# Optimization experiments

Measured on AMD Instinct MI355X. Metric: run time of the kernel, lower is better.

The kernel has to match this reference:

```python
"""Hybrid diffusion / flow-matching backbone over latent tokens: DEPTH parallel-branch layers.

Inputs:
  x      (BATCH, SEQ, D_MODEL)      noisy latent tokens, raster order over a grid with GRID_W columns
  c      (BATCH, D_MODEL)           conditioning vector (timestep + pooled condition)
  ctx    (BATCH, CTX_LEN, D_MODEL)  context tokens (un-noised prefix of the same trunk)
  c_ctx  (D_MODEL,)                 learned constant conditioning vector for the context tokens
  plus stacked per-layer weights (leading axis DEPTH) and a final RMSNorm gain.
Output:
  (BATCH, SEQ, D_MODEL) latent stream after the final RMSNorm.

Each layer: adaLN-modulated RMSNorm -> ONE combined input projection whose columns are split among
(A) bidirectional RWKV-7 time mixing, (B) multi-head latent attention with decoupled 2-D rotary key,
(C) 2-D neighbourhood attention with learned relative-position bias, and per-channel branch gates;
each branch is projected to D_MODEL, merged by sigmoid gates, then one output projection; gated
residual add; adaLN-modulated RMSNorm -> squared-ReLU MLP; gated residual add.
"""
import jax, jax.numpy as jnp
from jax import lax

D_MODEL = 2048
BATCH = 1
SEQ = 8192
DEPTH = 4

GRID_W = 64
CTX_LEN = 256
RMS_EPS = 1e-6
N_BRANCH = 3
BRANCH_WIDTH = D_MODEL // 2

A_HEAD_DIM = 64
A_HEADS = BRANCH_WIDTH // A_HEAD_DIM
A_WIDTH = A_HEADS * A_HEAD_DIM
LORA_W = 96
LORA_A = 96
LORA_G = 256
GN_EPS = 64e-5
RWKV_COLS = 3 * A_WIDTH + 2 * LORA_W + 2 * LORA_A + LORA_G

QK_NOPE = 128
QK_ROPE = 64
V_DIM = 128
B_HEADS = BRANCH_WIDTH // V_DIM
Q_LORA = 448
KV_LORA = 128
MLA_COLS = Q_LORA + KV_LORA + QK_ROPE
MLA_SCALE = (QK_NOPE + QK_ROPE) ** -0.5
ROPE_BASE = 10000.0

C_HEAD_DIM = 64
C_HEADS = BRANCH_WIDTH // C_HEAD_DIM
C_WIDTH = C_HEADS * C_HEAD_DIM
WIN_ROWS = 8
WIN_COLS = 16
NA_COLS = 3 * C_WIDTH
NA_SCALE = C_HEAD_DIM ** -0.5

GATE_COLS = N_BRANCH * D_MODEL
IN_COLS = RWKV_COLS + MLA_COLS + NA_COLS + GATE_COLS
D_FF = 4 * D_MODEL
Q_BLOCK = 128


def split_cols(u, sizes):
    out, start = [], 0
    for s in sizes:
        out.append(u[..., start:start + s])
        start += s
    return out


def rms_norm(x, g):
    xf = x.astype(jnp.float32)
    y = xf * lax.rsqrt(jnp.mean(xf * xf, axis=-1, keepdims=True) + RMS_EPS)
    return (y * g.astype(jnp.float32)).astype(x.dtype)


def modulate(h, shift, scale):
    return h * (1.0 + scale) + shift


def sq_relu_mlp(h, w1, w2):
    return jnp.square(jax.nn.relu(h @ w1)) @ w2


def axial_angles(seq):
    t = jnp.arange(seq)
    row = (t // GRID_W).astype(jnp.float32)
    col = (t % GRID_W).astype(jnp.float32)
    n_freq = QK_ROPE // 4
    inv = ROPE_BASE ** (-jnp.arange(n_freq, dtype=jnp.float32) / n_freq)
    return row[:, None] * inv[None, :], col[:, None] * inv[None, :]


def rotate_half(x, ang):
    n = x.shape[-1] // 2
    cos, sin = jnp.cos(ang).astype(x.dtype), jnp.sin(ang).astype(x.dtype)
    x1, x2 = x[..., :n], x[..., n:]
    return jnp.concatenate([x1 * cos - x2 * sin, x1 * sin + x2 * cos], axis=-1)


def rope_2d(x, ang_row, ang_col):
    h = QK_ROPE // 2
    return jnp.concatenate([rotate_half(x[..., :h], ang_row), rotate_half(x[..., h:], ang_col)], axis=-1)


def blocked_attention(q, k, v, scale):
    B, Tq, H, dq = q.shape
    nb = Tq // Q_BLOCK
    qb = jnp.moveaxis(q.reshape(B, nb, Q_BLOCK, H, dq), 1, 0)

    def one_block(qi):
        s = jnp.einsum("bqhd,bkhd->bhqk", qi, k).astype(jnp.float32) * scale
        p = jax.nn.softmax(s, axis=-1).astype(v.dtype)
        return jnp.einsum("bhqk,bkhd->bqhd", p, v)

    o = lax.map(one_block, qb)
    return jnp.moveaxis(o, 0, 1).reshape(B, Tq, H * v.shape[-1])


def dw_conv3(u, w):
    up = jnp.pad(u, ((0, 0), (1, 1), (0, 0)))
    return w[0] * up[:, :-2] + w[1] * up[:, 1:-1] + w[2] * up[:, 2:]


def heads_a(t):
    return t.reshape(*t.shape[:-1], A_HEADS, A_HEAD_DIM)


def rwkv_prepare(u, lp):
    B, T, _ = u.shape
    f32 = jnp.float32
    u = dw_conv3(u, lp["rwkv_conv"])
    r, k, v, wd, ad, gd = split_cols(u, (A_WIDTH, A_WIDTH, A_WIDTH, 2 * LORA_W, 2 * LORA_A, LORA_G))
    wd = wd.reshape(B, T, 2, LORA_W)
    ad = ad.reshape(B, T, 2, LORA_A)
    z = (lp["rwkv_w0"] + jnp.einsum("btzl,zlc->btzc", jnp.tanh(wd), lp["rwkv_w_up"])).astype(f32)
    decay = jnp.exp(-jnp.exp(-jax.nn.softplus(-z) - 0.5))
    a = jax.nn.sigmoid((lp["rwkv_a0"] + jnp.einsum("btzl,zlc->btzc", ad, lp["rwkv_a_up"])).astype(f32))
    kf = k.astype(f32)
    kk = heads_a(kf * lp["rwkv_k_k"].astype(f32))
    kk = kk / jnp.maximum(jnp.sqrt(jnp.sum(kk * kk, axis=-1, keepdims=True)), 1e-12)
    k_dir = kf[:, :, None, :] * (1.0 + (a - 1.0) * lp["rwkv_k_a"].astype(f32))
    return {"r": heads_a(r.astype(f32)), "k": heads_a(k_dir), "v": heads_a(v.astype(f32)),
            "kk": kk, "w": heads_a(decay), "a": heads_a(a), "gd": gd}


def rwkv7_scan(s0, p, d, reverse, with_outputs):
    w, k, a = p["w"][:, :, d], p["k"][:, :, d], p["a"][:, :, d]
    kk, v = p["kk"], p["v"]
    xs = (w, k, v, kk, kk * a) + ((p["r"],) if with_outputs else ())
    xs = tuple(jnp.moveaxis(t, 1, 0) for t in xs)

    def step(S, inp):
        w_t, k_t, v_t, kk_t, b_t = inp[:5]
        sa = jnp.einsum("bhvk,bhk->bhv", S, kk_t)
        S = S * w_t[:, :, None, :] - sa[..., None] * b_t[:, :, None, :] + v_t[..., None] * k_t[:, :, None, :]
        y = jnp.einsum("bhvk,bhk->bhv", S, inp[5]) if with_outputs else None
        return S, y

    s_fin, ys = lax.scan(step, s0, xs, reverse=reverse)
    return s_fin, (jnp.moveaxis(ys, 0, 1) if with_outputs else None)


def rwkv_readout(y, p, lp):
    B, T = y.shape[:2]
    mu = jnp.mean(y, axis=-1, keepdims=True)
    var = jnp.mean(jnp.square(y - mu), axis=-1, keepdims=True)
    yn = ((y - mu) * lax.rsqrt(var + GN_EPS)).reshape(B, T, A_WIDTH) * lp["rwkv_ln_g"] + lp["rwkv_ln_b"]
    k_mean = 0.5 * (p["k"][:, :, 0] + p["k"][:, :, 1])
    bonus = (jnp.sum(p["r"] * k_mean * lp["rwkv_r_k"], axis=-1, keepdims=True) * p["v"]).reshape(B, T, A_WIDTH)
    g = jax.nn.sigmoid(p["gd"]) @ lp["rwkv_g_up"]
    return (yn + bonus) * g


def rwkv_mixer(u, u_c, lp, need_ctx_out):
    p, pc = rwkv_prepare(u, lp), rwkv_prepare(u_c, lp)
    s0 = jnp.zeros((u.shape[0], A_HEADS, A_HEAD_DIM, A_HEAD_DIM), jnp.float32)
    ys, ys_c = [], []
    for d, reverse in enumerate((False, True)):
        s_ctx, y_c = rwkv7_scan(s0, pc, d, reverse, need_ctx_out)
        _, y_l = rwkv7_scan(s_ctx, p, d, reverse, True)
        ys.append(y_l)
        ys_c.append(y_c)
    out = rwkv_readout(ys[0] + ys[1], p, lp).astype(u.dtype)
    out_c = rwkv_readout(ys_c[0] + ys_c[1], pc, lp).astype(u.dtype) if need_ctx_out else None
    return out, out_c


def mla_queries(u, lp, ang_row, ang_col, rotate):
    B, T, _ = u.shape
    q = (rms_norm(u[..., :Q_LORA], lp["mla_q_norm_g"]) @ lp["mla_w_uq"]).reshape(B, T, B_HEADS, QK_NOPE + QK_ROPE)
    if rotate:
        q = jnp.concatenate([q[..., :QK_NOPE], rope_2d(q[..., QK_NOPE:], ang_row[:, None], ang_col[:, None])], axis=-1)
    return q


def mla_keys(u, lp, ang_row, ang_col, rotate):
    B, T, _ = u.shape
    _, kvd, kr = split_cols(u, (Q_LORA, KV_LORA, QK_ROPE))
    kv = (rms_norm(kvd, lp["mla_kv_norm_g"]) @ lp["mla_w_ukv"]).reshape(B, T, B_HEADS, QK_NOPE + V_DIM)
    k_pe = rope_2d(kr, ang_row, ang_col) if rotate else kr
    k = jnp.concatenate([kv[..., :QK_NOPE], jnp.broadcast_to(k_pe[:, :, None, :], (B, T, B_HEADS, QK_ROPE))], axis=-1)
    return k, kv[..., QK_NOPE:]


def mla_mixer(u, u_c, lp, ang_row, ang_col, need_ctx_out):
    k_c, v_c = mla_keys(u_c, lp, None, None, False)
    k_l, v_l = mla_keys(u, lp, ang_row, ang_col, True)
    q_l = mla_queries(u, lp, ang_row, ang_col, True)
    k_all = jnp.concatenate([k_c, k_l], axis=1)
    v_all = jnp.concatenate([v_c, v_l], axis=1)
    out = blocked_attention(q_l, k_all, v_all, MLA_SCALE)
    out_c = blocked_attention(mla_queries(u_c, lp, None, None, False), k_c, v_c, MLA_SCALE) if need_ctx_out else None
    return out, out_c


def na_mixer(u, u_c, rpb, need_ctx_out):
    B, T, _ = u.shape
    L = u_c.shape[1]
    rows = T // GRID_W
    wr = min(WIN_ROWS, rows)
    q, k, v = [t.reshape(B, rows, GRID_W, C_HEADS, C_HEAD_DIM) for t in split_cols(u, (C_WIDTH,) * 3)]
    qc, kc, vc = [t.reshape(B, L, C_HEADS, C_HEAD_DIM) for t in split_cols(u_c, (C_WIDTH,) * 3)]
    cols = jnp.arange(GRID_W)
    col_idx = jnp.clip(cols - WIN_COLS // 2, 0, GRID_W - WIN_COLS)[:, None] + jnp.arange(WIN_COLS)
    rpb_cols = rpb[:, :, col_idx - cols[:, None] + WIN_COLS - 1]
    n_win = wr * WIN_COLS

    def one_row(i):
        r0 = jnp.clip(i - wr // 2, 0, rows - wr)
        q_i = lax.dynamic_index_in_dim(q, i, axis=1, keepdims=False)
        k_win = lax.dynamic_slice_in_dim(k, r0, wr, axis=1)[:, :, col_idx]
        v_win = lax.dynamic_slice_in_dim(v, r0, wr, axis=1)[:, :, col_idx]
        bias = jnp.take(rpb_cols, r0 + jnp.arange(wr) - i + WIN_ROWS - 1, axis=1)
        s_win = (jnp.einsum("bqhd,brqchd->bhqrc", q_i, k_win).astype(jnp.float32) * NA_SCALE
                 + jnp.transpose(bias, (0, 2, 1, 3))[None].astype(jnp.float32))
        s_ctx = jnp.einsum("bqhd,bkhd->bhqk", q_i, kc).astype(jnp.float32) * NA_SCALE
        s = jnp.concatenate([s_win.reshape(B, C_HEADS, GRID_W, n_win), s_ctx], axis=-1)
        p = jax.nn.softmax(s, axis=-1).astype(v.dtype)
        p_win = p[..., :n_win].reshape(B, C_HEADS, GRID_W, wr, WIN_COLS)
        return (jnp.einsum("bhqrc,brqchd->bqhd", p_win, v_win)
                + jnp.einsum("bhqk,bkhd->bqhd", p[..., n_win:], vc))

    o = lax.map(one_row, jnp.arange(rows))
    out = jnp.moveaxis(o, 0, 1).reshape(B, T, C_WIDTH)
    out_c = blocked_attention(qc, kc, vc, NA_SCALE) if need_ctx_out else None
    return out, out_c


def merge_branches(ys, ug, w_branch, w_out):
    gates = jax.nn.sigmoid(ug.astype(jnp.float32)).astype(ug.dtype)
    merged = gates[..., :D_MODEL] * (ys[0] @ w_branch[0])
    for i in range(1, N_BRANCH):
        merged = merged + gates[..., i * D_MODEL:(i + 1) * D_MODEL] * (ys[i] @ w_branch[i])
    return merged @ w_out


def token_mixers(h, hc, lp, ang_row, ang_col, need_ctx_out):
    sizes = (RWKV_COLS, MLA_COLS, NA_COLS, GATE_COLS)
    ua, ub, uc, ug = split_cols(h @ lp["w_in"], sizes)
    ua_c, ub_c, uc_c, ug_c = split_cols(hc @ lp["w_in"], sizes)
    ya, ya_c = rwkv_mixer(ua, ua_c, lp, need_ctx_out)
    yb, yb_c = mla_mixer(ub, ub_c, lp, ang_row, ang_col, need_ctx_out)
    yc, yc_c = na_mixer(uc, uc_c, lp["na_rpb"], need_ctx_out)
    out = merge_branches((ya, yb, yc), ug, lp["w_branch"], lp["w_out"])
    out_c = merge_branches((ya_c, yb_c, yc_c), ug_c, lp["w_branch"], lp["w_out"]) if need_ctx_out else None
    return out, out_c


def trunk_layer(x, xc, mod_lat, mod_ctx, lp, ang_row, ang_col, need_ctx_out):
    sh_a, sc_a, g_a, sh_m, sc_m, g_m = jnp.split(mod_lat, 6, axis=-1)
    csh_a, csc_a, cg_a, csh_m, csc_m, cg_m = jnp.split(mod_ctx, 6, axis=-1)
    h = modulate(rms_norm(x, lp["norm_mix_g"]), sh_a, sc_a)
    hc = modulate(rms_norm(xc, lp["norm_mix_g"]), csh_a, csc_a)
    mix, mix_c = token_mixers(h, hc, lp, ang_row, ang_col, need_ctx_out)
    x = x + g_a * mix
    x = x + g_m * sq_relu_mlp(modulate(rms_norm(x, lp["norm_mlp_g"]), sh_m, sc_m), lp["mlp_w1"], lp["mlp_w2"])
    if not need_ctx_out:
        return x, None
    xc = xc + cg_a * mix_c
    xc = xc + cg_m * sq_relu_mlp(modulate(rms_norm(xc, lp["norm_mlp_g"]), csh_m, csc_m), lp["mlp_w1"], lp["mlp_w2"])
    return x, xc


def setup_inputs(seed: int = 0) -> dict:
    key = jax.random.key(seed)
    ks = iter(jax.random.split(key, 40))

    def nrm(shape, scale):
        return scale * jax.random.normal(next(ks), shape, jnp.float32)

    L = DEPTH
    return {
        "x": nrm((BATCH, SEQ, D_MODEL), 1.0),
        "c": nrm((BATCH, D_MODEL), 1.0),
        "ctx": nrm((BATCH, CTX_LEN, D_MODEL), 1.0),
        "c_ctx": nrm((D_MODEL,), 1.0),
        "ada_w": nrm((L, D_MODEL, 6 * D_MODEL), 0.5 * D_MODEL ** -0.5),
        "ada_b": nrm((L, 6 * D_MODEL), 0.02),
        "norm_mix_g": 1.0 + nrm((L, D_MODEL), 0.05),
        "norm_mlp_g": 1.0 + nrm((L, D_MODEL), 0.05),
        "w_in": nrm((L, D_MODEL, IN_COLS), D_MODEL ** -0.5),
        "rwkv_conv": jnp.array([0.25, 0.5, 0.25], jnp.float32)[None, :, None] + nrm((L, 3, RWKV_COLS), 0.05),
        "rwkv_w0": -2.5 + nrm((L, 2, A_WIDTH), 1.5),
        "rwkv_w_up": nrm((L, 2, LORA_W, A_WIDTH), 0.5 * LORA_W ** -0.5),
        "rwkv_a0": nrm((L, 2, A_WIDTH), 0.5),
        "rwkv_a_up": nrm((L, 2, LORA_A, A_WIDTH), 0.5 * LORA_A ** -0.5),
        "rwkv_g_up": nrm((L, LORA_G, A_WIDTH), LORA_G ** -0.5),
        "rwkv_k_k": 0.85 + nrm((L, A_WIDTH), 0.05),
        "rwkv_k_a": 1.0 + nrm((L, A_WIDTH), 0.05),
        "rwkv_r_k": nrm((L, A_HEADS, A_HEAD_DIM), 0.1),
        "rwkv_ln_g": 1.0 + nrm((L, A_WIDTH), 0.05),
        "rwkv_ln_b": nrm((L, A_WIDTH), 0.02),
        "mla_q_norm_g": 1.0 + nrm((L, Q_LORA), 0.05),
        "mla_w_uq": nrm((L, Q_LORA, B_HEADS * (QK_NOPE + QK_ROPE)), Q_LORA ** -0.5),
        "mla_kv_norm_g": 1.0 + nrm((L, KV_LORA), 0.05),
        "mla_w_ukv": nrm((L, KV_LORA, B_HEADS * (QK_NOPE + V_DIM)), KV_LORA ** -0.5),
        "na_rpb": nrm((L, C_HEADS, 2 * WIN_ROWS - 1, 2 * WIN_COLS - 1), 0.1),
        "w_branch": nrm((L, N_BRANCH, BRANCH_WIDTH, D_MODEL), BRANCH_WIDTH ** -0.5),
        "w_out": nrm((L, D_MODEL, D_MODEL), D_MODEL ** -0.5),
        "mlp_w1": nrm((L, D_MODEL, D_FF), D_MODEL ** -0.5),
        "mlp_w2": nrm((L, D_FF, D_MODEL), D_FF ** -0.5),
        "final_norm_g": 1.0 + nrm((D_MODEL,), 0.05),
    }


def reference(x, c, ctx, c_ctx, ada_w, ada_b, norm_mix_g, norm_mlp_g, w_in, rwkv_conv, rwkv_w0, rwkv_w_up,
              rwkv_a0, rwkv_a_up, rwkv_g_up, rwkv_k_k, rwkv_k_a, rwkv_r_k, rwkv_ln_g, rwkv_ln_b,
              mla_q_norm_g, mla_w_uq, mla_kv_norm_g, mla_w_ukv, na_rpb, w_branch, w_out, mlp_w1, mlp_w2,
              final_norm_g):
    ang_row, ang_col = axial_angles(x.shape[1])
    s_lat = jax.nn.silu(c)
    s_ctx = jax.nn.silu(c_ctx)
    xc = ctx
    for l in range(DEPTH):
        lp = {
            "norm_mix_g": norm_mix_g[l], "norm_mlp_g": norm_mlp_g[l], "w_in": w_in[l],
            "rwkv_conv": rwkv_conv[l], "rwkv_w0": rwkv_w0[l], "rwkv_w_up": rwkv_w_up[l],
            "rwkv_a0": rwkv_a0[l], "rwkv_a_up": rwkv_a_up[l], "rwkv_g_up": rwkv_g_up[l],
            "rwkv_k_k": rwkv_k_k[l], "rwkv_k_a": rwkv_k_a[l], "rwkv_r_k": rwkv_r_k[l],
            "rwkv_ln_g": rwkv_ln_g[l], "rwkv_ln_b": rwkv_ln_b[l],
            "mla_q_norm_g": mla_q_norm_g[l], "mla_w_uq": mla_w_uq[l],
            "mla_kv_norm_g": mla_kv_norm_g[l], "mla_w_ukv": mla_w_ukv[l],
            "na_rpb": na_rpb[l], "w_branch": w_branch[l], "w_out": w_out[l],
            "mlp_w1": mlp_w1[l], "mlp_w2": mlp_w2[l],
        }
        mod_lat = (s_lat @ ada_w[l] + ada_b[l])[:, None, :]
        mod_ctx = s_ctx @ ada_w[l] + ada_b[l]
        x, xc = trunk_layer(x, xc, mod_lat, mod_ctx, lp, ang_row, ang_col, need_ctx_out=(l < DEPTH - 1))
    return rms_norm(x, final_norm_g)
```

## Files before the change

kernel.hip:

```cpp
#include <hip/hip_runtime.h>
#include <cstdio>
#include <cstdint>

#define LAS __attribute__((address_space(3)))
typedef unsigned short bf16_t;
typedef short bf16x8 __attribute__((ext_vector_type(8)));
typedef short bf16x4 __attribute__((ext_vector_type(4)));
typedef float f32x4 __attribute__((ext_vector_type(4)));
typedef float f32x2 __attribute__((ext_vector_type(2)));
typedef unsigned u32x4 __attribute__((ext_vector_type(4)));
typedef unsigned u32x2 __attribute__((ext_vector_type(2)));

constexpr int D = 2048, SEQ = 8192, CTXL = 256, MROWS = SEQ + CTXL, DEPTH = 4, GRIDW = 64;
constexpr int IN_COLS = 13568, RWKV_COLS = 3712, MLA_OFF = 3712, NA_OFF = 4352, GATE_OFF = 7424, DFF = 8192;
constexpr int AW = 1024;
constexpr int QLORA = 448, KVLORA = 128, QKROPE = 64, QKNOPE = 128, VDIM = 128, BHEADS = 8, QHD = 192;
constexpr float RMS_EPS = 1e-6f, GN_EPS = 64e-5f;
constexpr float LOG2E = 1.4426950408889634f;

constexpr size_t al256(size_t x) { return (x + 255) & ~(size_t)255; }
constexpr size_t WS_CTL = 0;
constexpr size_t CTL_BYTES = 65536;
constexpr size_t WS_MOD = WS_CTL + CTL_BYTES;
constexpr size_t WS_LBIAS = al256(WS_MOD + (size_t)DEPTH * 2 * 6 * D * 4);
constexpr size_t WS_ROPE = al256(WS_LBIAS + (size_t)DEPTH * 5 * AW * 4);
constexpr size_t WS_X = al256(WS_ROPE + (size_t)SEQ * 32 * 2 * 4);
constexpr size_t WS_H = al256(WS_X + (size_t)MROWS * D * 4);
constexpr size_t WS_U = al256(WS_H + (size_t)MROWS * D * 2);
constexpr size_t WS_WIN = al256(WS_U + (size_t)MROWS * IN_COLS * 2);
constexpr size_t WS_W1 = al256(WS_WIN + (size_t)DEPTH * IN_COLS * D * 2);
constexpr size_t WS_W2 = al256(WS_W1 + (size_t)DEPTH * DFF * D * 2);
constexpr size_t WS_WB = al256(WS_W2 + (size_t)DEPTH * DFF * D * 2);
constexpr size_t WS_WO = al256(WS_WB + (size_t)DEPTH * D * 3072 * 2);
constexpr size_t WS_WUQ = al256(WS_WO + (size_t)DEPTH * D * D * 2);
constexpr size_t WS_WUKV = al256(WS_WUQ + (size_t)DEPTH * 1536 * 512 * 2);
constexpr size_t WS_WLORA = al256(WS_WUKV + (size_t)DEPTH * 2048 * 256 * 2);
constexpr size_t WS_RF = al256(WS_WLORA + (size_t)DEPTH * 5120 * 256 * 2);
constexpr size_t WS_KF = al256(WS_RF + (size_t)MROWS * AW * 4);
constexpr size_t WS_VF = al256(WS_KF + (size_t)MROWS * AW * 4);
constexpr size_t WS_WD = al256(WS_VF + (size_t)MROWS * AW * 4);
constexpr size_t WS_AD = al256(WS_WD + (size_t)2 * MROWS * AW * 4);
constexpr size_t WS_G = al256(WS_AD + (size_t)2 * MROWS * AW * 4);
constexpr size_t WS_Y = al256(WS_G + (size_t)MROWS * AW * 4);
constexpr size_t WS_LA = al256(WS_Y + (size_t)2 * MROWS * AW * 4);
constexpr size_t WS_QL = al256(WS_LA + (size_t)MROWS * 1280 * 2);
constexpr size_t WS_KVL = al256(WS_QL + (size_t)MROWS * 512 * 2);
constexpr size_t WS_KPE = al256(WS_KVL + (size_t)MROWS * 256 * 2);
constexpr size_t WS_Q = WS_KPE;
constexpr size_t WS_KC = al256(WS_Q + (size_t)MROWS * 1536 * 2);
constexpr size_t WS_VC = al256(WS_KC + (size_t)MROWS * 1536 * 2);
constexpr size_t WS_YCAT = al256(WS_VC + (size_t)MROWS * 1024 * 2);
constexpr size_t WS_MRG = WS_RF;
constexpr size_t WS_MRGB = al256(WS_YCAT + (size_t)MROWS * 3072 * 2);
constexpr size_t WS_MN = al256(WS_MRGB + (size_t)MROWS * D * 2);
constexpr size_t WS_RY = al256(WS_MN + (size_t)4224 * 2 * 4096 * 4);
constexpr size_t WS_SC = al256(WS_RY + (size_t)4224 * 4096 * 2);
constexpr size_t WS_CSCR = al256(WS_SC + (size_t)4224 * 4096 * 2);
constexpr size_t WS_PM = WS_MN;
constexpr size_t WS_PO = WS_PM + (size_t)12 * CTXL * D * 4;
constexpr size_t WS_P2 = WS_PO + (size_t)8 * CTXL * D * 4;
static_assert(WS_P2 + (size_t)32 * CTXL * D * 4 <= WS_RY, "partial slabs must fit the MN buffer");
constexpr size_t WS_END = al256(WS_CSCR + (size_t)64 * 65536 * 2);
static_assert(WS_KF == WS_RF + (size_t)MROWS * AW * 4, "MRG alias needs r|k contiguous");

constexpr int LDS_BYTES = 147456;
constexpr int LDS_BAR_OFF = LDS_BYTES - 16;
constexpr int NTHREADS = 512;

typedef __bf16 bf16x2n __attribute__((ext_vector_type(2)));
__device__ __forceinline__ unsigned cvt_pk_bf16(float lo, float hi) { return __builtin_bit_cast(unsigned, __builtin_convertvector((f32x2){lo, hi}, bf16x2n)); }
__device__ __forceinline__ bf16_t f2bf(float f) { return __builtin_bit_cast(bf16_t, (__bf16)f); }
__device__ __forceinline__ float bf2f(bf16_t h) { return __uint_as_float(((unsigned)h) << 16); }
__device__ __forceinline__ float bflo(unsigned w) { return __uint_as_float(w << 16); }
__device__ __forceinline__ float bfhi(unsigned w) { return __uint_as_float(w & 0xFFFF0000u); }
__device__ __forceinline__ float sigmoidf_(float x) { return __builtin_amdgcn_rcpf(1.0f + __expf(-x)); }
__device__ __forceinline__ void unpack8(const u32x4 w, float (&f)[8]) { f[0] = bflo(w.x); f[1] = bfhi(w.x); f[2] = bflo(w.y); f[3] = bfhi(w.y); f[4] = bflo(w.z); f[5] = bfhi(w.z); f[6] = bflo(w.w); f[7] = bfhi(w.w); }
__device__ __forceinline__ u32x4 pack8(const float (&f)[8]) { u32x4 w; w.x = cvt_pk_bf16(f[0], f[1]); w.y = cvt_pk_bf16(f[2], f[3]); w.z = cvt_pk_bf16(f[4], f[5]); w.w = cvt_pk_bf16(f[6], f[7]); return w; }

__device__ __forceinline__ void lds_barrier() { asm volatile("s_waitcnt lgkmcnt(0)\n\ts_barrier" ::: "memory"); }
__device__ __forceinline__ f32x4 zero4v() { f32x4 z = (f32x4){0.f, 0.f, 0.f, 0.f}; asm volatile("" : "+v"(z)); return z; }
__device__ __forceinline__ float shx(float v, int m, int lane) { return __int_as_float(__builtin_amdgcn_ds_bpermute((lane ^ m) << 2, __float_as_int(v))); }
__device__ __forceinline__ float rows_max(float x) {
    const auto r = __builtin_amdgcn_permlane16_swap(__float_as_uint(x), __float_as_uint(x), false, false); x = fmaxf(__uint_as_float(r[0]), __uint_as_float(r[1]));
    const auto q = __builtin_amdgcn_permlane32_swap(__float_as_uint(x), __float_as_uint(x), false, false); return fmaxf(__uint_as_float(q[0]), __uint_as_float(q[1]));
}
__device__ __forceinline__ float rows_sum(float x) {
    const auto r = __builtin_amdgcn_permlane16_swap(__float_as_uint(x), __float_as_uint(x), false, false); x = __uint_as_float(r[0]) + __uint_as_float(r[1]);
    const auto q = __builtin_amdgcn_permlane32_swap(__float_as_uint(x), __float_as_uint(x), false, false); return __uint_as_float(q[0]) + __uint_as_float(q[1]);
}
__device__ __forceinline__ float wave_sum(float x, int  ) {
    x += __int_as_float(__builtin_amdgcn_update_dpp(0, __float_as_int(x), 0xB1, 0xF, 0xF, true));
    x += __int_as_float(__builtin_amdgcn_update_dpp(0, __float_as_int(x), 0x4E, 0xF, 0xF, true));
    x += __int_as_float(__builtin_amdgcn_update_dpp(0, __float_as_int(x), 0x141, 0xF, 0xF, true));
    x += __int_as_float(__builtin_amdgcn_update_dpp(0, __float_as_int(x), 0x140, 0xF, 0xF, true));
    const int xi = __float_as_int(x);
    return (__int_as_float(__builtin_amdgcn_readlane(xi, 0)) + __int_as_float(__builtin_amdgcn_readlane(xi, 16))) +
           (__int_as_float(__builtin_amdgcn_readlane(xi, 32)) + __int_as_float(__builtin_amdgcn_readlane(xi, 48)));
}

#define XB_TMO      128
#define XB_XCNT(j)  (256  + 64 * (j))
#define XB_XSUB(j)  (1280 + 64 * (j))
#define XB_XGEN(j)  (2304 + 64 * (j))
#define XB_TOP      3328
#define XB_TOPGEN   3392
#define XCD_BAR_WORDS 3456
#define XB_SPIN_CAP (1u << 22)

__device__ __forceinline__ unsigned xb_ld(unsigned* p)              { return __hip_atomic_load(p, __ATOMIC_RELAXED, __HIP_MEMORY_SCOPE_AGENT); }
__device__ __forceinline__ unsigned xb_add(unsigned* p, unsigned v) { return __hip_atomic_fetch_add(p, v, __ATOMIC_RELAXED, __HIP_MEMORY_SCOPE_AGENT); }
__device__ __forceinline__ unsigned xb_xcc_id() { return (unsigned)__builtin_amdgcn_s_getreg((3 << 11) | 20) & 0xFu; }
#define XB_SPIN(cond, bar) do { unsigned _sp = 0; while (cond) { __builtin_amdgcn_s_sleep(1); \
    if ((++_sp & 255u) == 0u) { if (xb_ld(&(bar)[XB_TMO])) break; if (_sp > XB_SPIN_CAP) { atomicAdd(&(bar)[XB_TMO], 1u); break; } } } } while (0)

struct XcdBarrier { unsigned* bar; unsigned x; volatile LAS unsigned* st; };

__device__ __forceinline__ XcdBarrier xcd_barrier_post(unsigned* bar, volatile LAS unsigned* st) {
    XcdBarrier b; b.bar = bar; b.x = xb_xcc_id(); b.st = st;
    if (threadIdx.x == 0) (void)xb_add(&bar[XB_XCNT(b.x)], 1u);
    return b;
}
__device__ __forceinline__ void xcd_barrier_complete(unsigned* bar, unsigned x, unsigned& nloc, unsigned& nx) {
    const unsigned G = gridDim.x * gridDim.y * gridDim.z;
    unsigned sum, cnt, mine, sp = 0u;
    for (;;) {
        sum = 0u; cnt = 0u; mine = 0u;
#pragma unroll
        for (unsigned j = 0; j < 16; ++j) { const unsigned c = xb_ld(&bar[XB_XCNT(j)]); sum += c; cnt += (c > 0u) ? 1u : 0u; mine = (j == x) ? c : mine; }
        if (sum == G) break;
        __builtin_amdgcn_s_sleep(1);
        if ((++sp & 255u) == 0u) { if (xb_ld(&bar[XB_TMO])) break; if (sp > XB_SPIN_CAP) { atomicAdd(&bar[XB_TMO], 1u); break; } }
    }
    nloc = mine > 0u ? mine : 1u; nx = cnt > 0u ? cnt : 1u;
}
__device__ __forceinline__ void xcd_barrier(const XcdBarrier& b) {
    asm volatile("s_waitcnt vmcnt(0)" ::: "memory");
    __syncthreads();
    if (threadIdx.x == 0) {
        unsigned* bar = b.bar;
        __builtin_amdgcn_s_waitcnt(0);
        unsigned nloc = b.st[0], nx = b.st[1];
        if (nloc == 0u) { xcd_barrier_complete(bar, b.x, nloc, nx); b.st[0] = nloc; b.st[1] = nx; }
        const unsigned old = xb_add(&bar[XB_XSUB(b.x)], 1u);
        const unsigned gen = old / nloc;
        if (old + 1u == (gen + 1u) * nloc) {
            __builtin_amdgcn_fence(__ATOMIC_RELEASE, "agent");
            asm volatile("s_waitcnt vmcnt(0)" ::: "memory");
            const unsigned og = xb_add(&bar[XB_TOP], 1u);
            const unsigned tg = og / nx;
            if (og + 1u == (tg + 1u) * nx) xb_add(&bar[XB_TOPGEN], 1u);
            else XB_SPIN(xb_ld(&bar[XB_TOPGEN]) == tg, bar);
            __builtin_amdgcn_fence(__ATOMIC_ACQUIRE, "agent");
            xb_add(&bar[XB_XGEN(b.x)], 1u);
            asm volatile("s_waitcnt vmcnt(0)" ::: "memory");
        } else {
            XB_SPIN(xb_ld(&bar[XB_XGEN(b.x)]) == gen, bar);
            __builtin_amdgcn_fence(__ATOMIC_ACQUIRE, "agent");
            asm volatile("s_waitcnt vmcnt(0)" ::: "memory");
        }
    }
    __syncthreads();
}

namespace pg8 {
constexpr int BM = 256, BK = 64, HALF = 128, HTB = HALF * BK * 2, STAGE_BYTES = 8 * HTB, NXCD = 8, WGM = 4;
__host__ __device__ __forceinline__ int lds_byte(int r, int c) { const int st = (r >> 4) * 2 + (c >> 5), rr = r & 15, cc = c & 31, ob = rr * 64 + cc * 2; return st * 1024 + (ob ^ (((ob >> 9) & 1) << 5)); }
__host__ __device__ __forceinline__ void stage_rc(int b, int& R, int& C) { const int st = b / 1024, sb = b % 1024, swz = sb ^ (((sb >> 9) & 1) << 5); R = (st >> 1) * 16 + swz / 64; C = (st & 1) * 32 + (swz % 64) / 2; }
__host__ __device__ __forceinline__ int perm32(int rho) { const int n = rho >> 4, i = rho & 15; return 8 * (i >> 2) + 4 * n + (i & 3); }

struct Unit { int pm, pn; };
struct Gemm { const bf16_t* A; const bf16_t* Bt; int M, N, K, lda, ldb;
    long pstepA = -1, pstepB = -1, qstepB = 0; };

struct StaticOrder {
    int nM, nN, nwg, G, c;
    __device__ __forceinline__ void init(int M, int N, int G_, int c_) { nM = M / BM; nN = N / BM; nwg = nM * nN; G = G_; c = c_; }
    __device__ __forceinline__ bool next(int i, Unit& u) const {
        const long L = (long)i * G + c; if (L >= nwg) return false;
        int wgid = (int)L; { const int q = nwg / NXCD, r = nwg % NXCD, xcd = wgid % NXCD, off = wgid / NXCD; wgid = (xcd < r ? xcd * (q + 1) : r * (q + 1) + (xcd - r) * q) + off; }
        const int nig = WGM * nN, gid = wgid / nig, fm = gid * WGM, gsz = (nM - fm) < WGM ? (nM - fm) : WGM;
        u.pm = fm + ((wgid % nig) % gsz); u.pn = (wgid % nig) / gsz; return true;
    }
};

struct LoraOrder {
    int G, c;
    __device__ __forceinline__ void init(int G_, int c_) { G = G_; c = c_; }
    __device__ __forceinline__ bool next(int i, Unit& u) const {
        const int L = i * G + c; if (L >= 5 * 132) return false;
        const int grp = L / 132, r = L - grp * 132;
        u.pm = grp * (MROWS / 256) + (r % (MROWS / 256)); u.pn = grp * 4 + r / (MROWS / 256); return true;
    }
};

template <class Epi, class Sched, int MIDK = 0, bool ALIGN_EPI = true>
__device__ __forceinline__ void gemm_phase(LAS unsigned char* lds, const Gemm g, const Sched& S, const Epi& E, const int tid) {
    const int wid = __builtin_amdgcn_readfirstlane(tid >> 6), lane = tid & 63, wr = wid >> 2, wc = wid & 3, fr = lane & 15, fq = lane >> 4;
    int nt = g.K / BK; asm volatile("" : "+s"(nt));
    unsigned voffA[2], voffB[2];
#pragma unroll
    for (int i = 0; i < 2; ++i) { int R, C; stage_rc(tid * 16 + i * 8192, R, C); const int Rb = Epi::PERM ? ((R & ~31) + perm32(R & 31)) : R;
        voffA[i] = (unsigned)(R * g.lda + C) * 2u; voffB[i] = (unsigned)(Rb * g.ldb + C) * 2u; }
    const size_t kstep = (size_t)(BK * 2);
    const size_t hstepA = (size_t)HALF * g.lda * 2, hstepB = (size_t)HALF * g.ldb * 2;
    const size_t tstepA = g.pstepA < 0 ? 2 * hstepA : (size_t)g.pstepA, tstepB = g.pstepB < 0 ? 2 * hstepB : (size_t)g.pstepB, qB = (size_t)g.qstepB;
    const unsigned ldsw = (unsigned)wid * 1024u;
    const int aoff = lds_byte(wr * 64 + fr, fq * 8), boff = lds_byte(wc * 32 + fr, fq * 8);
#define PG8_SA(b, h) (((b) * 2 + (h)) * HTB)
#define PG8_SB(b, h) ((4 + (b) * 2 + (h)) * HTB)
#define PG8_STAGE(bufoff, gbase, voff) do { _Pragma("unroll") for (int _i = 0; _i < 2; ++_i) \
        __builtin_amdgcn_global_load_lds((const unsigned*)((const char*)(gbase) + (voff)[_i]), (LAS unsigned*)(lds + (bufoff) + ldsw + _i * 8192), 16, 0, 0); } while (0)
#define PG8_LDA(dst, b, h) do { _Pragma("unroll") for (int m = 0; m < 4; ++m) _Pragma("unroll") for (int k = 0; k < 2; ++k) dst[m][k] = *(const LAS bf16x8*)(lds + PG8_SA(b, h) + aoff + m * 2048 + k * 1024); } while (0)
#define PG8_LDB(dst, b, h) do { _Pragma("unroll") for (int n = 0; n < 2; ++n) _Pragma("unroll") for (int k = 0; k < 2; ++k) dst[n][k] = *(const LAS bf16x8*)(lds + PG8_SB(b, h) + boff + n * 2048 + k * 1024); } while (0)
#define PG8_MMA(ai, bj, At, Bt) do { __builtin_amdgcn_s_setprio(1); _Pragma("unroll") for (int m = 0; m < 4; ++m) _Pragma("unroll") for (int n = 0; n < 2; ++n) _Pragma("unroll") for (int k = 0; k < 2; ++k) \
        acc[ai][bj][m][n] = __builtin_amdgcn_mfma_f32_16x16x32_bf16(Bt[n][k], At[m][k], acc[ai][bj][m][n], 0, 0, 0); __builtin_amdgcn_s_setprio(0); } while (0)
#define PG8_WAIT_V(n) asm volatile("s_waitcnt vmcnt(" #n ")" ::: "memory")
#define PG8_WAIT_L(n) asm volatile("s_waitcnt lgkmcnt(" #n ")" ::: "memory")
#define PG8_BAR __builtin_amdgcn_s_barrier()
#define PG8_SCHED __builtin_amdgcn_sched_barrier(0)
    Unit cur, nxt; int ui = 0;
    if (!S.next(0, cur)) return;
    f32x4 acc[2][2][4][2];
#pragma unroll
    for (int a = 0; a < 2; ++a)
#pragma unroll
        for (int b = 0; b < 2; ++b)
#pragma unroll
            for (int m = 0; m < 4; ++m)
#pragma unroll
                for (int n = 0; n < 2; ++n) acc[a][b][m][n] = zero4v();
    bf16x8 At[4][2], B0[2][2], B1[2][2];
    const char* cA = (const char*)g.A + (size_t)cur.pm * tstepA; const char* cB = (const char*)g.Bt + (size_t)cur.pn * tstepB + (size_t)cur.pm * qB;
    PG8_STAGE(PG8_SB(0, 0), cB, voffB); PG8_STAGE(PG8_SB(0, 1), cB + hstepB, voffB); PG8_STAGE(PG8_SA(0, 0), cA, voffA); PG8_STAGE(PG8_SA(0, 1), cA + hstepA, voffA);
    if (wr == 1) PG8_BAR;
    PG8_WAIT_V(2); PG8_BAR;
    PG8_STAGE(PG8_SB(1, 0), cB + kstep, voffB); PG8_STAGE(PG8_SA(1, 0), cA + kstep, voffA); PG8_STAGE(PG8_SB(1, 1), cB + hstepB + kstep, voffB);
    PG8_WAIT_V(6); PG8_BAR;
    for (;;) {
        const bool has_next = S.next(ui + 1, nxt);
        const char* nA = has_next ? (const char*)g.A + (size_t)nxt.pm * tstepA : cA; const char* nB = has_next ? (const char*)g.Bt + (size_t)nxt.pn * tstepB + (size_t)nxt.pm * qB : cB;
        for (int t = 0; t < nt; t += 2) {
            const bool last = (t == nt - 2);
            const char* a1 = cA + (size_t)(t + 1) * kstep;
            const char* a2 = last ? nA : cA + (size_t)(t + 2) * kstep; const char* b2 = last ? nB : cB + (size_t)(t + 2) * kstep;
            const char* a3 = a2 + kstep; const char* b3 = b2 + kstep;
            PG8_LDB(B0, 0, 0); PG8_LDB(B1, 0, 1); PG8_SCHED; PG8_LDA(At, 0, 0); PG8_STAGE(PG8_SA(1, 1), a1 + hstepA, voffA);
            PG8_WAIT_V(8); PG8_WAIT_L(0); PG8_BAR; PG8_MMA(0, 0, At, B0); PG8_MMA(0, 1, At, B1); PG8_BAR; PG8_SCHED;
            PG8_LDA(At, 0, 1); PG8_STAGE(PG8_SB(0, 0), b2, voffB); PG8_STAGE(PG8_SB(0, 1), b2 + hstepB, voffB); PG8_STAGE(PG8_SA(0, 0), a2, voffA);
            PG8_WAIT_V(8); PG8_WAIT_L(0); PG8_BAR; PG8_MMA(1, 0, At, B0); PG8_MMA(1, 1, At, B1); PG8_BAR; PG8_SCHED;
            PG8_LDB(B0, 1, 0); PG8_LDB(B1, 1, 1); PG8_SCHED; PG8_LDA(At, 1, 0); PG8_STAGE(PG8_SA(0, 1), a2 + hstepA, voffA);
            PG8_WAIT_V(8); PG8_WAIT_L(0); PG8_BAR; PG8_MMA(0, 0, At, B0); PG8_MMA(0, 1, At, B1); PG8_BAR; PG8_SCHED;
            PG8_LDA(At, 1, 1); PG8_STAGE(PG8_SB(1, 0), b3, voffB); PG8_STAGE(PG8_SB(1, 1), b3 + hstepB, voffB); PG8_STAGE(PG8_SA(1, 0), a3, voffA);
            PG8_WAIT_V(8); PG8_WAIT_L(0); PG8_BAR; PG8_MMA(1, 0, At, B0); PG8_MMA(1, 1, At, B1); PG8_BAR; PG8_SCHED;
            if constexpr (MIDK > 0) { if (((t + 2) % MIDK) == 0 && t + 2 < nt) { int ln_; asm volatile("v_mbcnt_lo_u32_b32 %0, -1, 0\n\tv_mbcnt_hi_u32_b32 %0, -1, %0" : "=v"(ln_)); E.mid(acc, cur, (t + 2) / MIDK - 1, wr, wc, ln_ & 15, ln_ >> 4); } }
        }
        if constexpr (ALIGN_EPI) { if (wr == 0) PG8_BAR; }
        { int ln_; asm volatile("v_mbcnt_lo_u32_b32 %0, -1, 0\n\tv_mbcnt_hi_u32_b32 %0, -1, %0" : "=v"(ln_)); E(acc, cur, wr, wc, ln_ & 15, ln_ >> 4); }
        if (!has_next) break;
#pragma unroll
        for (int a = 0; a < 2; ++a)
#pragma unroll
            for (int b = 0; b < 2; ++b)
#pragma unroll
                for (int m = 0; m < 4; ++m)
#pragma unroll
                    for (int n = 0; n < 2; ++n) acc[a][b][m][n] = zero4v();
        cur = nxt; cA = nA; cB = nB; ++ui;
        if constexpr (ALIGN_EPI) { if (wr == 1) PG8_BAR; }
    }
    PG8_WAIT_V(0);
    if constexpr (!ALIGN_EPI) { if (wr == 0) PG8_BAR; }
    PG8_BAR;
#undef PG8_SA
#undef PG8_SB
#undef PG8_STAGE
#undef PG8_LDA
#undef PG8_LDB
#undef PG8_MMA
#undef PG8_WAIT_V
#undef PG8_WAIT_L
#undef PG8_BAR
#undef PG8_SCHED
}

template <int ACT  > struct EpiBf16 {
    static constexpr bool PERM = true;
    bf16_t* O; int ldc;
    __device__ __forceinline__ void operator()(const f32x4 (&acc)[2][2][4][2], const Unit& u, int wr, int wc, int fr, int fq) const {
        const int row0 = u.pm * BM + wr * 64 + fr, col0 = u.pn * BM + wc * 32 + 8 * fq;
#pragma unroll
        for (int ai = 0; ai < 2; ++ai)
#pragma unroll
            for (int m = 0; m < 4; ++m) { bf16_t* rowp = O + (size_t)(row0 + ai * HALF + m * 16) * ldc + col0;
#pragma unroll
                for (int bj = 0; bj < 2; ++bj) { f32x4 v0 = acc[ai][bj][m][0], v1 = acc[ai][bj][m][1];
                    if (ACT == 1) {
#pragma unroll
                        for (int j = 0; j < 4; ++j) { const float a = fmaxf(v0[j], 0.f), b = fmaxf(v1[j], 0.f); v0[j] = a * a; v1[j] = b * b; } }
                    u32x4 w; w.x = cvt_pk_bf16(v0[0], v0[1]); w.y = cvt_pk_bf16(v0[2], v0[3]); w.z = cvt_pk_bf16(v1[0], v1[1]); w.w = cvt_pk_bf16(v1[2], v1[3]);
                    *(u32x4*)(rowp + bj * HALF) = w; } }
    }
};

struct EpiKV {
    static constexpr bool PERM = true;
    bf16_t* KC; bf16_t* VC;
    __device__ __forceinline__ void operator()(const f32x4 (&acc)[2][2][4][2], const Unit& u, int wr, int wc, int fr, int fq) const {
        const int row0 = u.pm * BM + wr * 64 + fr, c0 = wc * 32 + 8 * fq;
#pragma unroll
        for (int ai = 0; ai < 2; ++ai)
#pragma unroll
            for (int m = 0; m < 4; ++m) { const size_t row = (size_t)(row0 + ai * HALF + m * 16);
#pragma unroll
                for (int bj = 0; bj < 2; ++bj) { const f32x4 v0 = acc[ai][bj][m][0], v1 = acc[ai][bj][m][1];
                    u32x4 w; w.x = cvt_pk_bf16(v0[0], v0[1]); w.y = cvt_pk_bf16(v0[2], v0[3]); w.z = cvt_pk_bf16(v1[0], v1[1]); w.w = cvt_pk_bf16(v1[2], v1[3]);
                    bf16_t* dst = (bj == 0) ? KC + row * 1536 + u.pn * 192 + c0 : VC + row * 1024 + u.pn * 128 + c0;
                    *(u32x4*)dst = w; } }
    }
};

struct EpiLora {
    static constexpr bool PERM = false;
    float* Z; const float* bias;
    __device__ __forceinline__ void operator()(const f32x4 (&acc)[2][2][4][2], const Unit& u, int wr, int wc, int fr, int fq) const {
        const int grp = u.pn >> 2;
        const int row0 = (u.pm - grp * (MROWS / 256)) * BM + wr * 64 + fr, col0 = (u.pn & 3) * BM + wc * 32 + 4 * fq;
        float* base = Z + (size_t)grp * MROWS * AW; const float* bp = bias + grp * AW + col0;
        f32x4 bv[2][2];
#pragma unroll
        for (int bj = 0; bj < 2; ++bj)
#pragma unroll
            for (int n = 0; n < 2; ++n) bv[bj][n] = *(const f32x4*)(bp + bj * HALF + n * 16);
#pragma unroll
        for (int ai = 0; ai < 2; ++ai)
#pragma unroll
            for (int m = 0; m < 4; ++m) { float* rowp = base + (size_t)(row0 + ai * HALF + m * 16) * AW + col0;
#pragma unroll
                for (int bj = 0; bj < 2; ++bj)
#pragma unroll
                    for (int n = 0; n < 2; ++n) *(f32x4*)(rowp + bj * HALF + n * 16) = acc[ai][bj][m][n] + bv[bj][n]; }
    }
};

struct EpiMerge {
    static constexpr bool PERM = true;
    bf16_t* Mb; const bf16_t* Ug;
    __device__ __forceinline__ void mid(f32x4 (&acc)[2][2][4][2], const Unit& u, int seg, int wr, int wc, int fr, int fq) const {
        const int row0 = u.pm * BM + wr * 64 + fr, col0 = u.pn * BM + wc * 32 + 8 * fq;
#pragma unroll
        for (int ai = 0; ai < 2; ++ai) {
            u32x4 ga[4][2], gb[4][2];
#pragma unroll
            for (int m = 0; m < 4; ++m) { const bf16_t* gp = Ug + (size_t)(row0 + ai * HALF + m * 16) * IN_COLS + seg * 2048 + col0;
#pragma unroll
                for (int bj = 0; bj < 2; ++bj) { ga[m][bj] = *(const u32x4*)(gp + bj * HALF); gb[m][bj] = *(const u32x4*)(gp + 2048 + bj * HALF); } }
            asm volatile("" ::: "memory");
#pragma unroll
            for (int m = 0; m < 4; ++m)
#pragma unroll
                for (int bj = 0; bj < 2; ++bj) {
                    float a[8], b[8]; unpack8(ga[m][bj], a); unpack8(gb[m][bj], b);
#pragma unroll
                    for (int e = 0; e < 8; ++e) { const float ea = __expf(-fminf(fmaxf(a[e], -30.f), 30.f)), eb = __expf(-fminf(fmaxf(b[e], -30.f), 30.f));
                        const float ratio = (1.0f + eb) * __builtin_amdgcn_rcpf(1.0f + ea);
                        acc[ai][bj][m][e >> 2][e & 3] *= ratio; }
                }
        }
    }
    __device__ __forceinline__ void operator()(const f32x4 (&acc)[2][2][4][2], const Unit& u, int wr, int wc, int fr, int fq) const {
        const int row0 = u.pm * BM + wr * 64 + fr, col0 = u.pn * BM + wc * 32 + 8 * fq;
#pragma unroll
        for (int ai = 0; ai < 2; ++ai) {
            u32x4 gq_[4][2];
#pragma unroll
            for (int m = 0; m < 4; ++m)
#pragma unroll
                for (int bj = 0; bj < 2; ++bj) gq_[m][bj] = *(const u32x4*)(Ug + (size_t)(row0 + ai * HALF + m * 16) * IN_COLS + 4096 + col0 + bj * HALF);
            asm volatile("" ::: "memory");
#pragma unroll
            for (int m = 0; m < 4; ++m) { const size_t row = (size_t)(row0 + ai * HALF + m * 16);
#pragma unroll
                for (int bj = 0; bj < 2; ++bj) { const int col = col0 + bj * HALF;
                    float gq[8]; unpack8(gq_[m][bj], gq);
                    f32x4 v0 = acc[ai][bj][m][0], v1 = acc[ai][bj][m][1];
#pragma unroll
                    for (int e = 0; e < 4; ++e) { v0[e] *= sigmoidf_(gq[e]); v1[e] *= sigmoidf_(gq[4 + e]); }
                    u32x4 w; w.x = cvt_pk_bf16(v0[0], v0[1]); w.y = cvt_pk_bf16(v0[2], v0[3]); w.z = cvt_pk_bf16(v1[0], v1[1]); w.w = cvt_pk_bf16(v1[2], v1[3]);
                    *(u32x4*)(Mb + row * D + col) = w; } }
        }
    }
};

struct EpiResid {
    static constexpr bool PERM = false;
    float* X; const float* gl; const float* gc;
    __device__ __forceinline__ void operator()(const f32x4 (&acc)[2][2][4][2], const Unit& u, int wr, int wc, int fr, int fq) const {
        const int row0 = u.pm * BM + wr * 64 + fr, col0 = u.pn * BM + wc * 32 + 4 * fq;
        const float* gate = (u.pm * BM < SEQ) ? gl : gc;
        f32x4 gv[2][2];
#pragma unroll
        for (int bj = 0; bj < 2; ++bj)
#pragma unroll
            for (int n = 0; n < 2; ++n) gv[bj][n] = *(const f32x4*)(gate + col0 + bj * HALF + n * 16);
#pragma unroll
        for (int ai = 0; ai < 2; ++ai) {
            f32x4 xv[4][2][2];
#pragma unroll
            for (int m = 0; m < 4; ++m)
#pragma unroll
                for (int bj = 0; bj < 2; ++bj)
#pragma unroll
                    for (int n = 0; n < 2; ++n) xv[m][bj][n] = *(const f32x4*)(X + (size_t)(row0 + ai * HALF + m * 16) * D + col0 + bj * HALF + n * 16);
            asm volatile("" ::: "memory");
#pragma unroll
            for (int m = 0; m < 4; ++m)
#pragma unroll
                for (int bj = 0; bj < 2; ++bj)
#pragma unroll
                    for (int n = 0; n < 2; ++n) *(f32x4*)(X + (size_t)(row0 + ai * HALF + m * 16) * D + col0 + bj * HALF + n * 16) = xv[m][bj][n] + acc[ai][bj][m][n] * gv[bj][n];
            asm volatile("" ::: "memory");
        }
    }
};

template <int GATE> struct EpiPartial {
    static constexpr bool PERM = false;
    float* P; const float* gate; const bf16_t* Ugc;
    __device__ __forceinline__ void operator()(const f32x4 (&acc)[2][2][4][2], const Unit& u, int wr, int wc, int fr, int fq) const {
        const int row0 = wr * 64 + fr, col0 = u.pn * BM + wc * 32 + 4 * fq;
        float* base = P + (size_t)u.pm * CTXL * D;
#pragma unroll
        for (int ai = 0; ai < 2; ++ai)
#pragma unroll
            for (int m = 0; m < 4; ++m) { const int row = row0 + ai * HALF + m * 16;
#pragma unroll
                for (int bj = 0; bj < 2; ++bj)
#pragma unroll
                    for (int n = 0; n < 2; ++n) { const int col = col0 + bj * HALF + n * 16;
                        f32x4 gv;
                        if (GATE == 0) gv = *(const f32x4*)(gate + col);
                        else { const u32x2 gw = *(const u32x2*)(Ugc + (size_t)row * IN_COLS + u.pm * 2048 + col);
                            gv[0] = sigmoidf_(bflo(gw.x)); gv[1] = sigmoidf_(bfhi(gw.x)); gv[2] = sigmoidf_(bflo(gw.y)); gv[3] = sigmoidf_(bfhi(gw.y)); }
                        *(f32x4*)(base + (size_t)row * D + col) = acc[ai][bj][m][n] * gv; } }
    }
};
}

struct Args { const float* in[30]; float* out; unsigned char* ws; int ph_lo, ph_hi, flags, pad_; };
enum { I_X = 0, I_C, I_CTX, I_CCTX, I_ADAW, I_ADAB, I_NMIXG, I_NMLPG, I_WIN, I_CONV, I_W0, I_WUP, I_A0, I_AUP, I_GUP, I_KK, I_KA, I_RK, I_LNG, I_LNB,
       I_QNG, I_WUQ, I_KVNG, I_WUKV, I_RPB, I_WBR, I_WOUT, I_W1, I_W2, I_FNG };

struct Frame {
    LAS unsigned char* lds; int tid, lane, wave, bid, nb;
    const float* const* in; unsigned char* ws; float* out;
};

struct TJob { const float* src; bf16_t* dst; int K, Kpad, N, ldd; };

__device__ __forceinline__ TJob make_job(const Frame& F, int l, int j) {
    TJob t; unsigned char* ws = F.ws;
    switch (j) {
    case 0: t.src = F.in[I_WIN] + (size_t)l * D * IN_COLS; t.dst = (bf16_t*)(ws + WS_WIN) + (size_t)l * IN_COLS * D; t.K = D; t.Kpad = D; t.N = IN_COLS; t.ldd = D; break;
    case 1: t.src = F.in[I_W1] + (size_t)l * D * DFF; t.dst = (bf16_t*)(ws + WS_W1) + (size_t)l * DFF * D; t.K = D; t.Kpad = D; t.N = DFF; t.ldd = D; break;
    case 2: t.src = F.in[I_W2] + (size_t)l * DFF * D; t.dst = (bf16_t*)(ws + WS_W2) + (size_t)l * D * DFF; t.K = DFF; t.Kpad = DFF; t.N = D; t.ldd = DFF; break;
    case 3: case 4: case 5: t.src = F.in[I_WBR] + ((size_t)l * 3 + (j - 3)) * 1024 * D; t.dst = (bf16_t*)(ws + WS_WB) + (size_t)l * D * 3072 + (j - 3) * 1024; t.K = 1024; t.Kpad = 1024; t.N = D; t.ldd = 3072; break;
    case 6: t.src = F.in[I_WOUT] + (size_t)l * D * D; t.dst = (bf16_t*)(ws + WS_WO) + (size_t)l * D * D; t.K = D; t.Kpad = D; t.N = D; t.ldd = D; break;
    case 7: t.src = F.in[I_WUQ] + (size_t)l * QLORA * 1536; t.dst = (bf16_t*)(ws + WS_WUQ) + (size_t)l * 1536 * 512; t.K = QLORA; t.Kpad = 512; t.N = 1536; t.ldd = 512; break;
    case 8: t.src = F.in[I_WUKV] + (size_t)l * KVLORA * 2048; t.dst = (bf16_t*)(ws + WS_WUKV) + (size_t)l * 2048 * 256; t.K = KVLORA; t.Kpad = 256; t.N = 2048; t.ldd = 256; break;
    case 9: case 10: t.src = F.in[I_WUP] + ((size_t)l * 2 + (j - 9)) * 96 * AW; t.dst = (bf16_t*)(ws + WS_WLORA) + ((size_t)l * 5 + (j - 9)) * 1024 * 256; t.K = 96; t.Kpad = 256; t.N = AW; t.ldd = 256; break;
    case 11: case 12: t.src = F.in[I_AUP] + ((size_t)l * 2 + (j - 11)) * 96 * AW; t.dst = (bf16_t*)(ws + WS_WLORA) + ((size_t)l * 5 + 2 + (j - 11)) * 1024 * 256; t.K = 96; t.Kpad = 256; t.N = AW; t.ldd = 256; break;
    default: t.src = F.in[I_GUP] + (size_t)l * 256 * AW; t.dst = (bf16_t*)(ws + WS_WLORA) + ((size_t)l * 5 + 4) * 1024 * 256; t.K = 256; t.Kpad = 256; t.N = AW; t.ldd = 256; break;
    }
    return t;
}

__device__ __forceinline__ void transpose_job(const Frame& F, const TJob& J, int rot) {
    LAS float* tile = (LAS float*)F.lds;
    const int ntk = J.Kpad / 128, ntn = J.N / 64, ntiles = ntk * ntn;
    const int kr = F.tid >> 4, c4 = (F.tid & 15) * 4;
    const int sn = F.tid >> 3, k16 = (F.tid & 7) * 16;
    int start = F.bid - rot; if (start < 0) start += F.nb;
    f32x4 nx[4];
#define TJ_LOAD(ti_) do { const int tk_ = (ti_) / ntn, tn_ = (ti_) % ntn; \
        _Pragma("unroll") for (int it = 0; it < 4; ++it) { const int k = tk_ * 128 + kr + 32 * it; nx[it] = zero4v(); \
            if (k < J.K) nx[it] = *(const f32x4*)(J.src + (size_t)k * J.N + tn_ * 64 + c4); } } while (0)
    if (start < ntiles) TJ_LOAD(start);
    for (int ti = start; ti < ntiles; ti += F.nb) {
        const int tk = ti / ntn, tn = ti % ntn;
        f32x4 v[4];
#pragma unroll
        for (int it = 0; it < 4; ++it) v[it] = nx[it];
        if (ti + F.nb < ntiles) TJ_LOAD(ti + F.nb);
#pragma unroll
        for (int it = 0; it < 4; ++it) { LAS float* tp = tile + (kr + 32 * it) * 65 + c4; tp[0] = v[it][0]; tp[1] = v[it][1]; tp[2] = v[it][2]; tp[3] = v[it][3]; }
        lds_barrier();
        float e[16];
#pragma unroll
        for (int j = 0; j < 16; ++j) e[j] = tile[(k16 + j) * 65 + sn];
        u32x4 w0, w1; w0.x = cvt_pk_bf16(e[0], e[1]); w0.y = cvt_pk_bf16(e[2], e[3]); w0.z = cvt_pk_bf16(e[4], e[5]); w0.w = cvt_pk_bf16(e[6], e[7]);
        w1.x = cvt_pk_bf16(e[8], e[9]); w1.y = cvt_pk_bf16(e[10], e[11]); w1.z = cvt_pk_bf16(e[12], e[13]); w1.w = cvt_pk_bf16(e[14], e[15]);
        bf16_t* dp = J.dst + (size_t)(tn * 64 + sn) * J.ldd + tk * 128 + k16;
        *(u32x4*)dp = w0; *(u32x4*)(dp + 8) = w1;
        lds_barrier();
    }
#undef TJ_LOAD
}

__device__ __forceinline__ void p0_prologue(const Frame& F) {
    unsigned char* ws = F.ws;
    int rot = 0;
    for (int l = 0; l < DEPTH; ++l)
        for (int j = 0; j < 14; ++j) { const TJob J = make_job(F, l, j); transpose_job(F, J, rot); rot = (rot + ((J.Kpad / 128) * (J.N / 64)) % F.nb) % F.nb; }
    {
        LAS float* sv = (LAS float*)F.lds;
        LAS float* red = (LAS float*)(F.lds + 16384);
        for (int i = F.tid; i < 2 * D; i += NTHREADS) { const float x = (i < D) ? F.in[I_C][i] : F.in[I_CCTX][i - D]; sv[i] = x * sigmoidf_(x); }
        __syncthreads();
        const int cg = F.tid & 15, ks = F.tid >> 4;
        for (int u = F.bid; u < DEPTH * 192; u += F.nb) {
            const int l = u / 192, cb = (u % 192) * 64;
            const float* wp = F.in[I_ADAW] + (size_t)l * D * (6 * D) + cb + cg * 4;
            f32x4 a0 = zero4v(), a1 = a0;
#pragma unroll 4
            for (int k = ks; k < D; k += 32) { const f32x4 w = *(const f32x4*)(wp + (size_t)k * (6 * D)); a0 += w * sv[k]; a1 += w * sv[D + k]; }
            LAS float* rp = red + (ks * 16 + cg) * 8;
#pragma unroll
            for (int j = 0; j < 4; ++j) { rp[j] = a0[j]; rp[4 + j] = a1[j]; }
            __syncthreads();
            if (F.tid < 128) {
                const int g2 = F.tid >> 3, e = F.tid & 7; float s = 0.f;
#pragma unroll 8
                for (int q = 0; q < 32; ++q) s += red[(q * 16 + g2) * 8 + e];
                const int col = cb + g2 * 4 + (e & 3), sidx = e >> 2;
                ((float*)(ws + WS_MOD))[((size_t)l * 2 + sidx) * (6 * D) + col] = s + F.in[I_ADAB][(size_t)l * (6 * D) + col];
            }
            __syncthreads();
        }
    }
    {
        float* rt = (float*)(ws + WS_ROPE);
        for (int i = F.bid * NTHREADS + F.tid; i < SEQ * 32; i += F.nb * NTHREADS) {
            const int t = i >> 5, j = i & 31;
            const float inv = powf(10000.0f, -(float)(j & 15) / 16.0f);
            const float pos = (j < 16) ? (float)(t / GRIDW) : (float)(t % GRIDW);
            const float ang = pos * inv;
            rt[2 * i] = cosf(ang); rt[2 * i + 1] = sinf(ang);
        }
    }
    {
        float* lb = (float*)(ws + WS_LBIAS);
        for (int i = F.bid * NTHREADS + F.tid; i < DEPTH * 5 * AW; i += F.nb * NTHREADS) { const int l = i / (5 * AW), r = i % (5 * AW), grp = r / AW, c = r % AW;
            lb[i] = grp < 2 ? F.in[I_W0][((size_t)l * 2 + grp) * AW + c] : (grp < 4 ? F.in[I_A0][((size_t)l * 2 + grp - 2) * AW + c] : 0.f); }
        f32x4* X = (f32x4*)(ws + WS_X);
        const f32x4* x = (const f32x4*)F.in[I_X]; const f32x4* cx = (const f32x4*)F.in[I_CTX];
        const size_t n1 = (size_t)SEQ * D / 4, n2 = (size_t)CTXL * D / 4;
        for (size_t i = (size_t)F.bid * NTHREADS + F.tid; i < n1 + n2; i += (size_t)F.nb * NTHREADS) X[i] = (i < n1) ? x[i] : cx[i - n1];
        u32x4* z = (u32x4*)(ws + WS_LA); const size_t nz = (WS_KPE - WS_LA) / 16;
        for (size_t i = (size_t)F.bid * NTHREADS + F.tid; i < nz; i += (size_t)F.nb * NTHREADS) z[i] = __builtin_bit_cast(u32x4, zero4v());
    }
}

__device__ __forceinline__ void norm_phase(const Frame& F, int l, int which, const float* parts, int nparts) {
    float* X = (float*)(F.ws + WS_X); bf16_t* H = (bf16_t*)(F.ws + WS_H);
    const float* g = F.in[which ? I_NMLPG : I_NMIXG] + (size_t)l * D;
    const float* mod = (const float*)(F.ws + WS_MOD) + (size_t)l * 2 * 6 * D;
    f32x4 ga[8], sh[8];
#pragma unroll
    for (int i = 0; i < 8; ++i) { const int c = i * 256 + F.lane * 4; const float* m = mod + which * 3 * D;
        ga[i] = *(const f32x4*)(g + c) * (*(const f32x4*)(m + D + c) + 1.0f); sh[i] = *(const f32x4*)(m + c); }
    bool ctxp = false;
    const int row0 = F.bid * 8 + F.wave, rstep = F.nb * 8;
    f32x4 nx[8];
    if (row0 < MROWS) {
#pragma unroll
        for (int i = 0; i < 8; ++i) nx[i] = *(const f32x4*)(X + (size_t)row0 * D + i * 256 + F.lane * 4);
    }
    for (int row = row0; row < MROWS; row += rstep) {
        float* xr = X + (size_t)row * D;
        f32x4 v[8]; float ss = 0.f;
#pragma unroll
        for (int i = 0; i < 8; ++i) v[i] = nx[i];
        if (row + rstep < MROWS) {
#pragma unroll
            for (int i = 0; i < 8; ++i) nx[i] = *(const f32x4*)(xr + (size_t)rstep * D + i * 256 + F.lane * 4);
        }
        if (row >= SEQ) {
            if (!ctxp) { ctxp = true; const float* m = mod + 6 * D + which * 3 * D;
#pragma unroll
                for (int i = 0; i < 8; ++i) { const int c = i * 256 + F.lane * 4; ga[i] = *(const f32x4*)(g + c) * (*(const f32x4*)(m + D + c) + 1.0f); sh[i] = *(const f32x4*)(m + c); } }
            if (nparts > 0) {
                const float* pp = parts + (size_t)(row - SEQ) * D + F.lane * 4;
                for (int s = 0; s < nparts; ++s) {
#pragma unroll
                    for (int i = 0; i < 8; ++i) v[i] += *(const f32x4*)(pp + (size_t)s * CTXL * D + i * 256);
                }
#pragma unroll
                for (int i = 0; i < 8; ++i) *(f32x4*)(xr + i * 256 + F.lane * 4) = v[i];
            }
        }
#pragma unroll
        for (int i = 0; i < 8; ++i) ss += v[i][0] * v[i][0] + v[i][1] * v[i][1] + v[i][2] * v[i][2] + v[i][3] * v[i][3];
        ss = wave_sum(ss, F.lane);
        const float rstd = rsqrtf(ss * (1.0f / D) + RMS_EPS);
#pragma unroll
        for (int i = 0; i < 8; ++i) {
            const f32x4 h = (v[i] * rstd) * ga[i] + sh[i];
            u32x2 w; w.x = cvt_pk_bf16(h[0], h[1]); w.y = cvt_pk_bf16(h[2], h[3]);
            *(u32x2*)(H + (size_t)row * D + i * 256 + F.lane * 4) = w;
        }
    }
}

__device__ __forceinline__ void final_norm_phase(const Frame& F) {
    const float* X = (const float*)(F.ws + WS_X); const float* g = F.in[I_FNG];
    for (int row = F.bid * 8 + F.wave; row < SEQ; row += F.nb * 8) {
        const float* xr = X + (size_t)row * D;
        f32x4 v[8]; float ss = 0.f;
#pragma unroll
        for (int i = 0; i < 8; ++i) { v[i] = *(const f32x4*)(xr + i * 256 + F.lane * 4); ss += v[i][0] * v[i][0] + v[i][1] * v[i][1] + v[i][2] * v[i][2] + v[i][3] * v[i][3]; }
        ss = wave_sum(ss, F.lane);
        const float rstd = rsqrtf(ss * (1.0f / D) + RMS_EPS);
#pragma unroll
        for (int i = 0; i < 8; ++i) { const int c = i * 256 + F.lane * 4; *(f32x4*)(F.out + (size_t)row * D + c) = (v[i] * rstd) * *(const f32x4*)(g + c); }
    }
}

__device__ __forceinline__ void prep1_phase(const Frame& F, int l) {
    unsigned char* ws = F.ws;
    const bf16_t* U = (const bf16_t*)(ws + WS_U);
    float* Rf = (float*)(ws + WS_RF); float* Kf = (float*)(ws + WS_KF); float* Vf = (float*)(ws + WS_VF);
    bf16_t* LA = (bf16_t*)(ws + WS_LA); bf16_t* QL = (bf16_t*)(ws + WS_QL); bf16_t* KVL = (bf16_t*)(ws + WS_KVL); bf16_t* KC = (bf16_t*)(ws + WS_KC);
    const float* conv = F.in[I_CONV] + (size_t)l * 3 * RWKV_COLS;
    const float* qg = F.in[I_QNG] + (size_t)l * QLORA; const float* kvg = F.in[I_KVNG] + (size_t)l * KVLORA;
    const float* rope = (const float*)(ws + WS_ROPE);
    const u32x4 zero4 = __builtin_bit_cast(u32x4, zero4v());
    LAS float* cw = (LAS float*)F.lds;
    __syncthreads();
    for (int i = F.tid; i < 3 * RWKV_COLS / 4; i += NTHREADS) *(LAS f32x4*)(cw + 4 * i) = *(const f32x4*)(conv + 4 * i);
    __syncthreads();
    for (int row = F.bid * 8 + F.wave; row < MROWS; row += F.nb * 8) {
        const bool lat = row < SEQ; const int rr = lat ? row : row - SEQ, slen = lat ? SEQ : CTXL;
        const bool hp = rr > 0, hn = rr < slen - 1;
        const bf16_t* uc = U + (size_t)row * IN_COLS;
        u32x4 wc_[8], wp_[8], wn_[8];
#pragma unroll
        for (int it = 0; it < 8; ++it) {
            const int gi = it * 64 + F.lane, col = (gi < RWKV_COLS / 8 ? gi : 0) * 8;
            wc_[it] = *(const u32x4*)(uc + col);
            wp_[it] = hp ? *(const u32x4*)(uc - IN_COLS + col) : zero4;
            wn_[it] = hn ? *(const u32x4*)(uc + IN_COLS + col) : zero4;
        }
        asm volatile("" ::: "memory");
#pragma unroll
        for (int it = 0; it < 8; ++it) {
            const int gi = it * 64 + F.lane;
            if (gi < RWKV_COLS / 8) {
                const int col = gi * 8;
                float c[8], p[8], n[8], o[8]; unpack8(wc_[it], c); unpack8(wp_[it], p); unpack8(wn_[it], n);
                const f32x4 k0a = *(const LAS f32x4*)(cw + col), k0b = *(const LAS f32x4*)(cw + col + 4);
                const f32x4 k1a = *(const LAS f32x4*)(cw + RWKV_COLS + col), k1b = *(const LAS f32x4*)(cw + RWKV_COLS + col + 4);
                const f32x4 k2a = *(const LAS f32x4*)(cw + 2 * RWKV_COLS + col), k2b = *(const LAS f32x4*)(cw + 2 * RWKV_COLS + col + 4);
#pragma unroll
                for (int j = 0; j < 4; ++j) { o[j] = k0a[j] * p[j] + k1a[j] * c[j] + k2a[j] * n[j]; o[4 + j] = k0b[j] * p[4 + j] + k1b[j] * c[4 + j] + k2b[j] * n[4 + j]; }
                if (it < 6) {
                    float* dst = (it < 2 ? Rf : (it < 4 ? Kf : Vf)) + (size_t)row * AW + (it & 1) * 512 + F.lane * 8;
                    *(f32x4*)dst = (f32x4){o[0], o[1], o[2], o[3]}; *(f32x4*)(dst + 4) = (f32x4){o[4], o[5], o[6], o[7]};
                } else if (col < 3264) {
                    const int d = (col - 3072) >= 96 ? 1 : 0, cc = (col - 3072) - 96 * d;
#pragma unroll
                    for (int j = 0; j < 8; ++j) o[j] = tanhf(o[j]);
                    *(u32x4*)(LA + ((size_t)d * MROWS + row) * 256 + cc) = pack8(o);
                } else if (col < 3456) {
                    const int d = (col - 3264) >= 96 ? 1 : 0, cc = (col - 3264) - 96 * d;
                    *(u32x4*)(LA + ((size_t)(2 + d) * MROWS + row) * 256 + cc) = pack8(o);
                } else {
#pragma unroll
                    for (int j = 0; j < 8; ++j) o[j] = sigmoidf_(o[j]);
                    *(u32x4*)(LA + ((size_t)4 * MROWS + row) * 256 + (col - 3456)) = pack8(o);
                }
            }
        }
        {
            float x[8]; float ss = 0.f;
            if (F.lane < 56) { unpack8(*(const u32x4*)(uc + MLA_OFF + F.lane * 8), x);
#pragma unroll
                for (int j = 0; j < 8; ++j) ss += x[j] * x[j]; }
            ss = wave_sum(ss, F.lane);
            const float rstd = rsqrtf(ss * (1.0f / QLORA) + RMS_EPS);
            if (F.lane < 56) {
#pragma unroll
                for (int j = 0; j < 8; ++j) x[j] = x[j] * rstd * qg[F.lane * 8 + j];
                *(u32x4*)(QL + (size_t)row * 512 + F.lane * 8) = pack8(x);
            }
            float y[8]; float s2 = 0.f;
            if (F.lane < 16) { unpack8(*(const u32x4*)(uc + MLA_OFF + QLORA + F.lane * 8), y);
#pragma unroll
                for (int j = 0; j < 8; ++j) s2 += y[j] * y[j]; }
            s2 = wave_sum(s2, F.lane);
            const float rstd2 = rsqrtf(s2 * (1.0f / KVLORA) + RMS_EPS);
            if (F.lane < 16) {
#pragma unroll
                for (int j = 0; j < 8; ++j) y[j] = y[j] * rstd2 * kvg[F.lane * 8 + j];
                *(u32x4*)(KVL + (size_t)row * 256 + F.lane * 8) = pack8(y);
            }
        }
        {
            const float xv = bf2f(uc[MLA_OFF + QLORA + KVLORA + F.lane]);
            const float pv = shx(xv, 16, F.lane);
            float o = xv;
            if (lat) {
                const int ai = (F.lane < 32 ? 0 : 16) + (F.lane & 15);
                const float cs = rope[((size_t)row * 32 + ai) * 2], sn = rope[((size_t)row * 32 + ai) * 2 + 1];
                o = ((F.lane & 16) == 0) ? (xv * cs - pv * sn) : (pv * sn + xv * cs);
            }
            const bf16_t ob = f2bf(o);
#pragma unroll
            for (int hh = 0; hh < 8; ++hh) KC[(size_t)row * 1536 + hh * 192 + 128 + F.lane] = ob;
        }
    }
}

constexpr int SC_TC = 32;
constexpr int SC_STEP_FLOATS = 6 * 64;
constexpr int SC_BUF_BYTES = SC_TC * SC_STEP_FLOATS * 4;
constexpr int SC_CS_OFF = 2 * SC_BUF_BYTES;
constexpr int SC_Y_OFF = SC_CS_OFF + 2 * SC_TC * 2 * 4;

__device__ __forceinline__ float dpp_allsum16(float x) {
    x += __int_as_float(__builtin_amdgcn_update_dpp(0, __float_as_int(x), 0xB1, 0xF, 0xF, true));
    x += __int_as_float(__builtin_amdgcn_update_dpp(0, __float_as_int(x), 0x4E, 0xF, 0xF, true));
    x += __int_as_float(__builtin_amdgcn_update_dpp(0, __float_as_int(x), 0x141, 0xF, 0xF, true));
    x += __int_as_float(__builtin_amdgcn_update_dpp(0, __float_as_int(x), 0x140, 0xF, 0xF, true));
    return x;
}

__device__ __forceinline__ int scan_row(int dir, int s) {
    if (dir == 0) return s < CTXL ? SEQ + s : s - CTXL;
    return s < CTXL ? SEQ + (CTXL - 1) - s : (SEQ - 1) - (s - CTXL);
}

__device__ __forceinline__ void readout_phase(const Frame& F, int l) {
    unsigned char* ws = F.ws;
    const float* Rf = (const float*)(ws + WS_RF); const float* Kf = (const float*)(ws + WS_KF); const float* Vf = (const float*)(ws + WS_VF);
    const float* A0 = (const float*)(ws + WS_AD); const float* A1 = A0 + (size_t)MROWS * AW;
    const float* Y0 = (const float*)(ws + WS_Y); const float* Y1 = Y0 + (size_t)MROWS * AW;
    const float* G = (const float*)(ws + WS_G);
    bf16_t* YC = (bf16_t*)(ws + WS_YCAT);
    const float* lng = F.in[I_LNG] + (size_t)l * AW; const float* lnb = F.in[I_LNB] + (size_t)l * AW;
    const float* ka = F.in[I_KA] + (size_t)l * AW; const float* rk = F.in[I_RK] + (size_t)l * AW;
    for (int it = F.bid * 8 + F.wave; it < MROWS * 16; it += F.nb * 8) {
        const int row = it >> 4, head = it & 15, c = head * 64 + F.lane;
        const size_t o = (size_t)row * AW + c;
        const float y = Y0[o] + Y1[o];
        const float mu = wave_sum(y, F.lane) * (1.0f / 64.0f);
        const float dv = y - mu;
        const float var = wave_sum(dv * dv, F.lane) * (1.0f / 64.0f);
        const float yn = dv * rsqrtf(var + GN_EPS) * lng[c] + lnb[c];
        const float k = Kf[o], kac = ka[c];
        const float kmean = 0.5f * (k * (1.0f + (sigmoidf_(A0[o]) - 1.0f) * kac) + k * (1.0f + (sigmoidf_(A1[o]) - 1.0f) * kac));
        const float bsum = wave_sum(Rf[o] * kmean * rk[c], F.lane);
        const float outv = (yn + bsum * Vf[o]) * G[o];
        YC[(size_t)row * 3072 + c] = f2bf(outv);
    }
}

constexpr float NEG_BIG = -1.0e30f;
__device__ __forceinline__ float fexp2(float x) { return __builtin_amdgcn_exp2f(x); }
__device__ __forceinline__ bf16x8 tr_pair(const LAS unsigned char* p0, const LAS unsigned char* p1) {
    const bf16x4 a = __builtin_amdgcn_ds_read_tr16_b64_v4i16((LAS bf16x4*)p0), b = __builtin_amdgcn_ds_read_tr16_b64_v4i16((LAS bf16x4*)p1);
    return (bf16x8){a[0], a[1], a[2], a[3], b[0], b[1], b[2], b[3]};
}
template <int NKS> __device__ __forceinline__ void sm_update(f32x4 (&s)[NKS], float& m, float& l, float& alpha, int lane, float sc) {
    float mx = fmaxf(fmaxf(s[0][0], s[0][1]), fmaxf(s[0][2], s[0][3]));
#pragma unroll
    for (int k = 1; k < NKS; ++k) mx = fmaxf(fmaxf(mx, s[k][0]), fmaxf(fmaxf(s[k][1], s[k][2]), s[k][3]));
    mx = rows_max(mx);
    const float mn = fmaxf(m, mx * sc); alpha = fexp2(m - mn); m = mn;
    float sum = 0.f;
#pragma unroll
    for (int k = 0; k < NKS; ++k) {
#pragma unroll
        for (int j = 0; j < 4; ++j) { const float p = fexp2(__builtin_fmaf(s[k][j], sc, -mn)); s[k][j] = p; sum += p; } }
    l = l * alpha + sum;
}
__device__ __forceinline__ bf16x8 pack_p(const f32x4 a, const f32x4 b) {
    u32x4 w; w.x = cvt_pk_bf16(a[0], a[1]); w.y = cvt_pk_bf16(a[2], a[3]); w.z = cvt_pk_bf16(b[0], b[1]); w.w = cvt_pk_bf16(b[2], b[3]);
    return __builtin_bit_cast(bf16x8, w);
}

typedef float f32x16 __attribute__((ext_vector_type(16)));
constexpr int MA_KSTR = 400, MA_VSTR = 288, MA_KBUF = 64 * MA_KSTR, MA_VBUF = 64 * MA_VSTR;
constexpr int MA_K_OFF = 0, MA_V_OFF = 3 * MA_KBUF;
static_assert(MA_V_OFF + 3 * MA_VBUF <= LDS_BAR_OFF - 64, "MLA LDS map");
#define MFMA32(a, b, c) __builtin_amdgcn_mfma_f32_32x32x16_bf16(a, b, c, 0, 0, 0)

__device__ __forceinline__ void mla_unit(const Frame& F, int h, int q0, int key0, int ntiles) {
    unsigned char* ws = F.ws;
    const bf16_t* Q = (const bf16_t*)(ws + WS_Q); const bf16_t* KC = (const bf16_t*)(ws + WS_KC); const bf16_t* VC = (const bf16_t*)(ws + WS_VC);
    const float* rope = (const float*)(ws + WS_ROPE);
    bf16_t* YC = (bf16_t*)(ws + WS_YCAT);
    const int ql = F.lane & 31, hh = F.lane >> 5, qr = q0 + F.wave * 32 + ql;
    constexpr float SC = 0.07216878364870322f * LOG2E;
    bf16x8 Qf[12];
    {
        const bf16_t* qp = Q + (size_t)qr * 1536 + h * QHD;
#pragma unroll
        for (int ks = 0; ks < 8; ++ks) Qf[ks] = *(const bf16x8*)(qp + 16 * ks + 8 * hh);
#pragma unroll
        for (int ks = 8; ks < 12; ++ks) {
            const int d0 = 16 * ks + 8 * hh;
            const u32x4 own = *(const u32x4*)(qp + d0);
            if (qr < SEQ) {
                const u32x4 par = *(const u32x4*)(qp + d0 + ((ks & 1) ? -16 : 16));
                float xo[8], xp[8], o[8]; unpack8(own, xo); unpack8(par, xp);
                const float* rp = rope + ((size_t)qr * 32 + ((ks - 8) >> 1) * 16 + 8 * hh) * 2;
#pragma unroll
                for (int j = 0; j < 8; ++j) { const float cs = rp[2 * j], sn = rp[2 * j + 1]; o[j] = (ks & 1) ? (xp[j] * sn + xo[j] * cs) : (xo[j] * cs - xp[j] * sn); }
                Qf[ks] = __builtin_bit_cast(bf16x8, pack8(o));
            } else Qf[ks] = __builtin_bit_cast(bf16x8, own);
        }
    }
    f32x16 O[4];
#pragma unroll
    for (int dt = 0; dt < 4; ++dt) { const f32x4 z = zero4v();
#pragma unroll
        for (int r = 0; r < 16; ++r) O[dt][r] = z[r & 3]; }
    float m = NEG_BIG, l = 0.f;
    unsigned ko[4], vo[3];
#pragma unroll
    for (int i = 0; i < 4; ++i) { const int sl = ((i < 3) ? (F.wave + 8 * i) : 24) * 64 + F.lane, key = sl / 25, part = sl - key * 25;
        ko[i] = (unsigned)((key0 + key) * 1536 + h * 192 + ((part < 24) ? part : 0) * 8) * 2u; }
#pragma unroll
    for (int i = 0; i < 3; ++i) { const int sl = ((i < 2) ? (F.wave + 8 * i) : (16 + (F.wave & 1))) * 64 + F.lane, key = sl / 18, part = sl - key * 18;
        vo[i] = (unsigned)((key0 + key) * 1024 + h * 128 + ((part < 16) ? part : 0) * 8) * 2u; }
    const __amdgpu_buffer_rsrc_t rK = __builtin_amdgcn_make_buffer_rsrc((void*)KC, 0, 0x7ffffff0, 0x00020000), rV = __builtin_amdgcn_make_buffer_rsrc((void*)VC, 0, 0x7ffffff0, 0x00020000);
#define MLA_DMA(t_, slot_) do { const int ks_ = (t_) * (64 * 1536 * 2), vs_ = (t_) * (64 * 1024 * 2); \
        LAS unsigned char* kb_ = F.lds + MA_K_OFF + (slot_) * MA_KBUF; LAS unsigned char* vb_ = F.lds + MA_V_OFF + (slot_) * MA_VBUF; \
        _Pragma("unroll") for (int i = 0; i < 3; ++i) __builtin_amdgcn_raw_ptr_buffer_load_lds(rK, (LAS void*)(kb_ + (F.wave + 8 * i) * 1024), 16, ko[i], ks_, 0, 0); \
        if (F.wave == 6) __builtin_amdgcn_raw_ptr_buffer_load_lds(rK, (LAS void*)(kb_ + 24 * 1024), 16, ko[3], ks_, 0, 0); \
        _Pragma("unroll") for (int i = 0; i < 2; ++i) __builtin_amdgcn_raw_ptr_buffer_load_lds(rV, (LAS void*)(vb_ + (F.wave + 8 * i) * 1024), 16, vo[i], vs_, 0, 0); \
        if (F.wave == 4 || F.wave == 5) __builtin_amdgcn_raw_ptr_buffer_load_lds(rV, (LAS void*)(vb_ + (16 + (F.wave & 1)) * 1024), 16, vo[2], vs_, 0, 0); } while (0)
    __syncthreads();
    MLA_DMA(0, 0); MLA_DMA(1, 1);
    asm volatile("s_waitcnt vmcnt(0)" ::: "memory");
    lds_barrier();
    const int krd = ql * MA_KSTR + 16 * hh;
    const int vrd = (4 * hh + ((F.lane & 15) >> 2)) * MA_VSTR + (((F.lane >> 4) & 1) * 16 + (F.lane & 3) * 4) * 2;
    f32x16 sA[2], sB[2];
    {   const LAS unsigned char* kb = F.lds + MA_K_OFF + krd;
#pragma unroll
        for (int kt = 0; kt < 2; ++kt) { { const f32x4 z = zero4v();
#pragma unroll
            for (int r = 0; r < 16; ++r) sA[kt][r] = z[r & 3]; }
#pragma unroll
            for (int ks = 0; ks < 12; ++ks) { const bf16x8 kf = *(const LAS bf16x8*)(kb + kt * 32 * MA_KSTR + ks * 32); sA[kt] = MFMA32(kf, Qf[ks], sA[kt]); } } }
    int c0 = 0, c1 = 1, c2 = 2;
    static_assert(((SEQ + CTXL) / 64) % 2 == 0, "tile loop is unrolled by two");
#define MLA_KOFF(i_) (((i_) / 12) * 32 * MA_KSTR + ((i_) % 12) * 32)
#define MLA_STEP(s, sn, t) do { \
        if ((t) + 2 < ntiles) MLA_DMA((t) + 2, c2); \
        const LAS unsigned char* kb = F.lds + MA_K_OFF + c1 * MA_KBUF + krd; \
        const LAS unsigned char* vb = F.lds + MA_V_OFF + c0 * MA_VBUF + vrd; \
        bf16x8 kq[3]; kq[0] = *(const LAS bf16x8*)(kb + MLA_KOFF(0)); kq[1] = *(const LAS bf16x8*)(kb + MLA_KOFF(1)); \
        f32x16 zc; { const f32x4 z = zero4v(); _Pragma("unroll") for (int r = 0; r < 16; ++r) zc[r] = z[r & 3]; } \
        float mx = s[0][0], mn = 0.f, alpha = 1.f, sum = 0.f; \
        u32x4 Pw[2][2]; \
        _Pragma("unroll") for (int i = 0; i < 24; ++i) { \
            if (i + 2 < 24) kq[(i + 2) % 3] = *(const LAS bf16x8*)(kb + MLA_KOFF(i + 2)); \
            sn[i / 12] = MFMA32(kq[i % 3], Qf[i % 12], (i % 12 == 0) ? zc : sn[i / 12]);                      \
            if (i < 4) { _Pragma("unroll") for (int r = 0; r < 8; ++r) mx = fmaxf(mx, s[i >> 1][8 * (i & 1) + r]); } \
            else if (i == 4) { const auto q2 = __builtin_amdgcn_permlane32_swap(__float_as_uint(mx), __float_as_uint(mx), false, false); mx = fmaxf(__uint_as_float(q2[0]), __uint_as_float(q2[1])); \
                mn = fmaxf(m, mx * SC); alpha = fexp2(m - mn); m = mn; } \
            else if (i < 21) { const int j = i - 5, kt = j >> 3, r0 = 2 * (j & 7); \
                const float p0 = fexp2(__builtin_fmaf(s[kt][r0], SC, -mn)), p1 = fexp2(__builtin_fmaf(s[kt][r0 + 1], SC, -mn)); sum += p0 + p1; \
                Pw[kt][(j & 7) >> 2][j & 3] = cvt_pk_bf16(p0, p1); \
                _Pragma("unroll") for (int r = 0; r < 4; ++r) O[j >> 2][4 * (j & 3) + r] *= alpha; } \
            else if (i == 21) { l = l * alpha + sum; asm volatile("" : "+v"(l)); } \
            __builtin_amdgcn_sched_barrier(0); \
        } \
          \
        _Pragma("unroll") for (int kt = 0; kt < 2; ++kt) \
            _Pragma("unroll") for (int s2 = 0; s2 < 2; ++s2) \
                _Pragma("unroll") for (int dt = 0; dt < 4; ++dt) { const LAS unsigned char* vp = vb + (32 * kt + 16 * s2) * MA_VSTR + dt * 64; \
                    const bf16x8 vf = tr_pair(vp, vp + 8 * MA_VSTR); \
                    O[dt] = MFMA32(vf, __builtin_bit_cast(bf16x8, Pw[kt][s2]), O[dt]); } \
        asm volatile("s_waitcnt vmcnt(0)" ::: "memory");                                         \
        lds_barrier(); \
        { const int x = c0; c0 = c1; c1 = c2; c2 = x; } } while (0)
    for (int t = 0; t < ntiles; t += 2) { MLA_STEP(sA, sB, t); MLA_STEP(sB, sA, t + 1); }
#undef MLA_STEP
#undef MLA_KOFF
#undef MLA_DMA
    {
        float lt = l;
        { const auto q2 = __builtin_amdgcn_permlane32_swap(__float_as_uint(lt), __float_as_uint(lt), false, false); lt = __uint_as_float(q2[0]) + __uint_as_float(q2[1]); }
        const float inv = 1.0f / lt;
        bf16_t* op = YC + (size_t)qr * 3072 + 1024 + h * VDIM + 4 * hh;
#pragma unroll
        for (int dt = 0; dt < 4; ++dt)
#pragma unroll
            for (int rg = 0; rg < 4; ++rg) { u32x2 w; w.x = cvt_pk_bf16(O[dt][4 * rg] * inv, O[dt][4 * rg + 1] * inv); w.y = cvt_pk_bf16(O[dt][4 * rg + 2] * inv, O[dt][4 * rg + 3] * inv);
                *(u32x2*)(op + 32 * dt + 8 * rg) = w; }
    }
}

constexpr int NA_KSTR = 288, NA_VSTR = 288, NA_KBUF = 64 * NA_KSTR, NA_VBUF = 64 * NA_VSTR;
constexpr int NA_K_OFF = 0, NA_V_OFF = 3 * NA_KBUF, NA_RPB_OFF = NA_V_OFF + 3 * NA_VBUF;
static_assert(NA_RPB_OFF + 4096 <= LDS_BAR_OFF - 64, "NA LDS map");

__device__ __forceinline__ void na_unit(const Frame& F, int l, int gi, int hp) {
    unsigned char* ws = F.ws;
    const bf16_t* U = (const bf16_t*)(ws + WS_U);
    bf16_t* YC = (bf16_t*)(ws + WS_YCAT);
    const int qi = F.lane & 15, g = F.lane >> 4, g4 = F.wave & 3, hh = F.wave >> 2, h = hp * 2 + hh;
    const bool lat = gi < 128;
    const int r0 = lat ? min(max(gi - 4, 0), 120) : 0;
    const int np = lat ? 12 : 4;
    const int qr = (lat ? gi * 64 : SEQ + (gi - 128) * 64) + 16 * g4 + qi;
    constexpr float SC = 0.125f * LOG2E;
    bf16x8 Qf[2];
#pragma unroll
    for (int kk = 0; kk < 2; ++kk) Qf[kk] = *(const bf16x8*)(U + (size_t)qr * IN_COLS + NA_OFF + h * 64 + 32 * kk + 8 * g);
    f32x4 O[4];
#pragma unroll
    for (int dt = 0; dt < 4; ++dt) O[dt] = zero4v();
    float m = NEG_BIG, lsum = 0.f;
    unsigned ko[3], vo[3];
#pragma unroll
    for (int i = 0; i < 3; ++i) { const int sl = ((i < 2) ? (F.wave + 8 * i) : (16 + (F.wave & 1))) * 64 + F.lane, key = sl / 18, part = sl - key * 18;
        const unsigned e = (unsigned)(key * IN_COLS + NA_OFF + hp * 128 + ((part < 16) ? part : 0) * 8);
        ko[i] = (e + 1024u) * 2u; vo[i] = (e + 2048u) * 2u; }
    const __amdgpu_buffer_rsrc_t rU = __builtin_amdgcn_make_buffer_rsrc((void*)U, 0, 0x7ffffff0, 0x00020000);
#define NA_PIECE_ROW(p) ((lat && (p) < 8) ? (r0 + (p)) * 64 : SEQ + ((p) - (lat ? 8 : 0)) * 64)
#define NA_DMA(p_, slot_) do { const int so_ = NA_PIECE_ROW(p_) * (IN_COLS * 2); \
        LAS unsigned char* kb_ = F.lds + NA_K_OFF + (slot_) * NA_KBUF; LAS unsigned char* vb_ = F.lds + NA_V_OFF + (slot_) * NA_VBUF; \
        _Pragma("unroll") for (int i = 0; i < 2; ++i) { __builtin_amdgcn_raw_ptr_buffer_load_lds(rU, (LAS void*)(kb_ + (F.wave + 8 * i) * 1024), 16, ko[i], so_, 0, 0); \
            __builtin_amdgcn_raw_ptr_buffer_load_lds(rU, (LAS void*)(vb_ + (F.wave + 8 * i) * 1024), 16, vo[i], so_, 0, 0); } \
        if (F.wave < 2) { __builtin_amdgcn_raw_ptr_buffer_load_lds(rU, (LAS void*)(kb_ + (16 + F.wave) * 1024), 16, ko[2], so_, 0, 0); \
            __builtin_amdgcn_raw_ptr_buffer_load_lds(rU, (LAS void*)(vb_ + (16 + F.wave) * 1024), 16, vo[2], so_, 0, 0); } } while (0)
    __syncthreads();
    if (lat) { LAS float* rp = (LAS float*)(F.lds + NA_RPB_OFF); const float* src = F.in[I_RPB] + ((size_t)l * 16 + hp * 2) * 465;
        for (int i = F.tid; i < 930; i += NTHREADS) rp[i] = src[i] * LOG2E; }
    NA_DMA(0, 0); NA_DMA(1, 1);
    asm volatile("s_waitcnt vmcnt(0)" ::: "memory");
    lds_barrier();
    const int c0 = (g4 == 0) ? 0 : (g4 == 1 ? 8 : (g4 == 2 ? 24 : 32));
    const int qc = 16 * g4 + qi, cs_ = min(max(qc - 8, 0), 48);
    const int krd = qi * NA_KSTR + hh * 128 + 16 * g;
    const int vrd = (4 * g + (qi >> 2)) * NA_VSTR + hh * 128 + (qi & 3) * 8;
    const LAS float* rpb = (const LAS float*)(F.lds + NA_RPB_OFF) + hh * 465;
    int sc = 0, sn2 = 2;
    for (int p = 0; p < np; ++p) {
        if (p + 2 < np) NA_DMA(p + 2, sn2);
        const LAS unsigned char* kb = F.lds + NA_K_OFF + sc * NA_KBUF;
        const LAS unsigned char* vb = F.lds + NA_V_OFF + sc * NA_VBUF;
        const bool win = lat && p < 8;
        const int ntl = win ? 1 : 2;
        for (int tl = 0; tl < ntl; ++tl) {
            const int kbase = win ? c0 : tl * 32;
            f32x4 s[2];
#pragma unroll
            for (int ks = 0; ks < 2; ++ks) {
                s[ks] = zero4v();
#pragma unroll
                for (int kk = 0; kk < 2; ++kk) {
                    const bf16x8 kf = *(const LAS bf16x8*)(kb + krd + (kbase + ks * 16) * NA_KSTR + kk * 64);
                    s[ks] = __builtin_amdgcn_mfma_f32_16x16x32_bf16(kf, Qf[kk], s[ks], 0, 0, 0);
                }
            }
            if (win) {
                const int dr = (r0 + p) - gi + 7;
#pragma unroll
                for (int ks = 0; ks < 2; ++ks)
#pragma unroll
                    for (int j = 0; j < 4; ++j) {
                        const int cc = c0 + 16 * ks + 4 * g + j, rel = cc - cs_;
                        const bool valid = (rel >= 0) && (rel < 16);
                        const int bi = min(max(cc - qc + 15, 0), 30);
                        const float bias = rpb[dr * 31 + bi];
                        s[ks][j] = valid ? (s[ks][j] * SC + bias) : NEG_BIG;
                    }
            } else {
#pragma unroll
                for (int ks = 0; ks < 2; ++ks) s[ks] = s[ks] * SC;
            }
            float alpha; sm_update<2>(s, m, lsum, alpha, F.lane, 1.0f);
#pragma unroll
            for (int dt = 0; dt < 4; ++dt) O[dt] = O[dt] * alpha;
            const bf16x8 P = pack_p(s[0], s[1]);
#pragma unroll
            for (int dt = 0; dt < 4; ++dt) {
                const LAS unsigned char* vp = vb + vrd + kbase * NA_VSTR + dt * 32;
                const bf16x8 vf = tr_pair(vp, vp + 16 * NA_VSTR);
                O[dt] = __builtin_amdgcn_mfma_f32_16x16x32_bf16(vf, P, O[dt], 0, 0, 0);
            }
        }
        if (p + 2 < np) { if (F.wave < 2) asm volatile("s_waitcnt vmcnt(6)" ::: "memory"); else asm volatile("s_waitcnt vmcnt(4)" ::: "memory"); }
        else asm volatile("s_waitcnt vmcnt(0)" ::: "memory");
        lds_barrier();
        sc = (sc == 2) ? 0 : sc + 1; sn2 = (sn2 == 2) ? 0 : sn2 + 1;
    }
#undef NA_DMA
#undef NA_PIECE_ROW
    const float lt = rows_sum(lsum);
    const float inv = 1.0f / lt;
    bf16_t* op = YC + (size_t)qr * 3072 + 2048 + h * 64 + 4 * g;
#pragma unroll
    for (int dt = 0; dt < 4; ++dt) { const f32x4 o = O[dt] * inv; u32x2 w; w.x = cvt_pk_bf16(o[0], o[1]); w.y = cvt_pk_bf16(o[2], o[3]); *(u32x2*)(op + dt * 16) = w; }
}

__device__ __forceinline__ void attn_phase(const Frame& F, int l, int flags) {
    if (!(flags & 2)) {
        for (int u = F.bid; u < 256; u += F.nb) mla_unit(F, u & 7, (u >> 3) * 256, 0, MROWS / 64);
        for (int v = F.nb - 1 - F.bid; v < 8; v += F.nb) mla_unit(F, v, SEQ, SEQ, CTXL / 64);
    }
    if (!(flags & 4)) {
        unsigned* q = (unsigned*)(F.ws + WS_CTL) + 8192 + l * 64;
        volatile LAS unsigned* slot = (volatile LAS unsigned*)(F.lds + LDS_BAR_OFF - 64);
        for (;;) {
            __syncthreads();
            if (F.tid == 0) *slot = __hip_atomic_fetch_add(q, 1u, __ATOMIC_RELAXED, __HIP_MEMORY_SCOPE_AGENT);
            __syncthreads();
            const int u = (int)*slot;
            if (u >= 1056) break;
            na_unit(F, l, u >> 3, u & 7);
        }
    }
}

constexpr int CH_NCH = MROWS / 64;
constexpr int CH_NTASK = 32 * CH_NCH;
constexpr int CS = 144;
constexpr int CF = 68;
constexpr int CIMG = 64 * CS;
constexpr int O_KT = 0, O_RT = CIMG, O_BH = 2 * CIMG, O_KH = 3 * CIMG, O_V = 4 * CIMG, O_BB = 5 * CIMG  , O_KB = 6 * CIMG  ,
              O_AAK = 7 * CIMG  , O_ARB = 8 * CIMG, O_ARK = 9 * CIMG, O_T = 10 * CIMG, O_AF = 11 * CIMG, O_TF = O_AF + 64 * CF * 4, O_TOT = O_TF + 64 * CF * 4,
              O_GL = O_TOT + 8 * 64 * 4, O_CHEND = O_GL + 256;
static_assert(O_CHEND <= LDS_BAR_OFF, "chunk LDS map");

__device__ __forceinline__ bf16x8 ch_rowread(const LAS unsigned char* img, int tile, int ks, int qi, int g) {
    return *(const LAS bf16x8*)(img + (16 * tile + qi) * CS + (32 * ks + 8 * g) * 2);
}
__device__ __forceinline__ bf16x8 ch_trread(const LAS unsigned char* img, int tile, int ks, int qi, int g) {
    const LAS unsigned char* p = img + (32 * ks + 8 * g + (qi >> 2)) * CS + (16 * tile + 4 * (qi & 3)) * 2;
    return tr_pair(p, p + 4 * CS);
}
__device__ __forceinline__ void ch_store_bf16(LAS unsigned char* img, int tr, int tc, int qi, int g, const f32x4 v) {
#pragma unroll
    for (int jj = 0; jj < 4; ++jj) *(LAS bf16_t*)(img + (16 * tr + 4 * g + jj) * CS + (16 * tc + qi) * 2) = f2bf(v[jj]);
}
#define MFMA_BF(a, b, c) __builtin_amdgcn_mfma_f32_16x16x32_bf16(a, b, c, 0, 0, 0)
#define MFMA_F32(a, b, c) __builtin_amdgcn_mfma_f32_16x16x4f32(a, b, c, 0, 0, 0)

__device__ __forceinline__ void rwkvA_phase(const Frame& F, int l) {
    unsigned char* ws = F.ws;
    const float* Rf = (const float*)(ws + WS_RF); const float* Kf = (const float*)(ws + WS_KF); const float* Vf = (const float*)(ws + WS_VF);
    float* MN = (float*)(ws + WS_MN); bf16_t* RY = (bf16_t*)(ws + WS_RY);
    const int qi = F.lane & 15, g = F.lane >> 4, tr = F.wave >> 1, tcb = (F.wave & 1) * 2;
    LAS unsigned char* L = F.lds;
    LAS float* Af = (LAS float*)(L + O_AF); LAS float* Tf = (LAS float*)(L + O_TF); LAS float* tot = (LAS float*)(L + O_TOT); LAS float* gL = (LAS float*)(L + O_GL);
    float pk_[8], pv_[8], pr_[8], pza_[8], pzw_[8];
#define RA_LOAD(task_) do { const int hd_ = (task_) / CH_NCH, c_ = (task_) - hd_ * CH_NCH, dir_ = hd_ & 1; \
        const size_t o0_ = (size_t)scan_row(dir_, c_ * 64 + F.wave * 8) * AW + (hd_ >> 1) * 64 + F.lane; const int ds_ = dir_ ? -AW : AW;        \
        const float* kp_ = Kf + o0_; const float* vp_ = Vf + o0_; const float* rp_ = Rf + o0_; \
        const float* zw_ = (const float*)(ws + WS_WD) + (size_t)dir_ * MROWS * AW + o0_; const float* za_ = (const float*)(ws + WS_AD) + (size_t)dir_ * MROWS * AW + o0_; \
        _Pragma("unroll") for (int e = 0; e < 8; ++e) { pk_[e] = kp_[e * ds_]; pv_[e] = vp_[e * ds_]; pr_[e] = rp_[e * ds_]; pza_[e] = za_[e * ds_]; pzw_[e] = zw_[e * ds_]; } } while (0)
    if (F.bid < CH_NTASK) RA_LOAD(F.bid);
    for (int task = F.bid; task < CH_NTASK; task += F.nb) {
        const f32x4 z4 = zero4v();
        const int hd = task / CH_NCH, c = task - hd * CH_NCH, head = hd >> 1, dir = hd & 1;
        const int ch = head * 64 + F.lane;
        const float kkc = F.in[I_KK][(size_t)l * AW + ch], kac = F.in[I_KA][(size_t)l * AW + ch];
        {
            float kk_[8], b_[8], kd_[8], r_[8], lw_[8], cl_[8];
            float run = 0.f;
#pragma unroll
            for (int e = 0; e < 8; ++e) {
                const int i = F.wave * 8 + e;
                const float k = pk_[e], a = sigmoidf_(pza_[e]);
                lw_[e] = -0.6065306597126334f * sigmoidf_(pzw_[e]);
                r_[e] = pr_[e];
                const float kkr = k * kkc;
                const float nrm = sqrtf(wave_sum(kkr * kkr, F.lane));
                kk_[e] = kkr * __builtin_amdgcn_rcpf(fmaxf(nrm, 1e-12f));
                b_[e] = kk_[e] * a;
                kd_[e] = k * (1.0f + (a - 1.0f) * kac);
                run += lw_[e]; cl_[e] = run;
                *(LAS bf16_t*)(L + O_V + i * CS + F.lane * 2) = f2bf(pv_[e]);
            }
            if (task + F.nb < CH_NTASK) RA_LOAD(task + F.nb);
            tot[F.wave * 64 + F.lane] = run;
            lds_barrier();
            float off = 0.f, all = 0.f;
#pragma unroll
            for (int w = 0; w < 8; ++w) { const float t = tot[w * 64 + F.lane]; all += t; off += (w < F.wave) ? t : 0.f; }
            if (F.wave == 0) gL[F.lane] = __expf(all);
#pragma unroll
            for (int e = 0; e < 8; ++e) {
                const int i = F.wave * 8 + e;
                const float cum = off + cl_[e], cumm = cum - lw_[e];
                const float ec = __expf(cum), em = __expf(cumm), ei = __expf(-cum), eh = __expf(all - cum);
                const int o = i * CS + F.lane * 2;
                *(LAS bf16_t*)(L + O_KT + o) = f2bf(kk_[e] * em);
                *(LAS bf16_t*)(L + O_RT + o) = f2bf(r_[e] * ec);
                *(LAS bf16_t*)(L + O_BB + o) = f2bf(b_[e] * ei);
                *(LAS bf16_t*)(L + O_KB + o) = f2bf(kd_[e] * ei);
                *(LAS bf16_t*)(L + O_BH + o) = f2bf(b_[e] * eh);
                *(LAS bf16_t*)(L + O_KH + o) = f2bf(kd_[e] * eh);
            }
        }
        lds_barrier();
        {
            f32x4 ab[2] = {z4, z4}, ak[2] = {z4, z4}, rb[2] = {z4, z4}, rk[2] = {z4, z4};
#pragma unroll
            for (int ks = 0; ks < 2; ++ks) {
                const bf16x8 aK = ch_rowread(L + O_KT, tr, ks, qi, g), aR = ch_rowread(L + O_RT, tr, ks, qi, g);
#pragma unroll
                for (int t = 0; t < 2; ++t) {
                    const bf16x8 bB = ch_rowread(L + O_BB, tcb + t, ks, qi, g), bK = ch_rowread(L + O_KB, tcb + t, ks, qi, g);
                    ab[t] = MFMA_BF(aK, bB, ab[t]); ak[t] = MFMA_BF(aK, bK, ak[t]); rb[t] = MFMA_BF(aR, bB, rb[t]); rk[t] = MFMA_BF(aR, bK, rk[t]);
                }
            }
#pragma unroll
            for (int t = 0; t < 2; ++t) {
                const int col = 16 * (tcb + t) + qi;
#pragma unroll
                for (int jj = 0; jj < 4; ++jj) {
                    const int row = 16 * tr + 4 * g + jj;
                    const bool lo = col < row, le = col <= row;
                    Af[row * CF + col] = lo ? ab[t][jj] : 0.f;
                    ak[t][jj] = lo ? ak[t][jj] : 0.f; rb[t][jj] = le ? rb[t][jj] : 0.f; rk[t][jj] = le ? rk[t][jj] : 0.f;
                }
                ch_store_bf16(L + O_AAK, tr, tcb + t, qi, g, ak[t]); ch_store_bf16(L + O_ARB, tr, tcb + t, qi, g, rb[t]); ch_store_bf16(L + O_ARK, tr, tcb + t, qi, g, rk[t]);
            }
        }
        lds_barrier();
        if (F.wave == 0) {
            float t[16];
#pragma unroll
            for (int i = 0; i < 16; ++i) {
                float acc = (i == qi) ? 1.f : 0.f;
                f32x4 ar[4];
#pragma unroll
                for (int q = 0; q < (i + 3) / 4; ++q) ar[q] = *(const LAS f32x4*)(Af + (16 * g + i) * CF + 16 * g + 4 * q);
#pragma unroll
                for (int j = 0; j < i; ++j) acc -= ar[j >> 2][j & 3] * t[j];
                t[i] = acc;
            }
#pragma unroll
            for (int i = 0; i < 16; ++i) Tf[(16 * g + i) * CF + 16 * g + qi] = t[i];
        }
        lds_barrier();
#pragma unroll 1
        for (int d = 1; d < 4; ++d) {
            if (F.wave < 4 - d) {
                const int bp = F.wave, b = bp + d;
                f32x4 X = z4;
                for (int bb = bp; bb < b; ++bb) {
#pragma unroll
                    for (int s = 0; s < 4; ++s) X = MFMA_F32(Af[(16 * b + qi) * CF + 16 * bb + 4 * s + g], Tf[(16 * bb + 4 * s + g) * CF + 16 * bp + qi], X);
                }
                f32x4 R = z4;
#pragma unroll
                for (int s = 0; s < 4; ++s) R = MFMA_F32(Tf[(16 * b + qi) * CF + 16 * b + 4 * g + s], X[s], R);
#pragma unroll
                for (int jj = 0; jj < 4; ++jj) Tf[(16 * b + 4 * g + jj) * CF + 16 * bp + qi] = -R[jj];
            }
            lds_barrier();
        }
        for (int idx = F.tid; idx < 4096; idx += NTHREADS) { const int row = idx >> 6, col = idx & 63;
            *(LAS bf16_t*)(L + O_T + row * CS + col * 2) = f2bf(((col >> 4) > (row >> 4)) ? 0.f : Tf[row * CF + col]); }
        lds_barrier();
        {
            f32x4 av[2] = {z4, z4}, p[2] = {z4, z4};
#pragma unroll
            for (int ks = 0; ks < 2; ++ks) {
                const bf16x8 aA = ch_rowread(L + O_AAK, tr, ks, qi, g), aT = ch_rowread(L + O_T, tr, ks, qi, g);
#pragma unroll
                for (int t = 0; t < 2; ++t) { av[t] = MFMA_BF(aA, ch_trread(L + O_V, tcb + t, ks, qi, g), av[t]); p[t] = MFMA_BF(aT, ch_trread(L + O_KT, tcb + t, ks, qi, g), p[t]); }
            }
#pragma unroll
            for (int t = 0; t < 2; ++t) { ch_store_bf16(L + O_BB, tr, tcb + t, qi, g, av[t]); ch_store_bf16(L + O_KB, tr, tcb + t, qi, g, p[t]); }
        }
        lds_barrier();
        {
            f32x4 q[2] = {z4, z4};
#pragma unroll
            for (int ks = 0; ks < 2; ++ks) {
                const bf16x8 aT = ch_rowread(L + O_T, tr, ks, qi, g);
#pragma unroll
                for (int t = 0; t < 2; ++t) q[t] = MFMA_BF(aT, ch_trread(L + O_BB, tcb + t, ks, qi, g), q[t]);
            }
#pragma unroll
            for (int t = 0; t < 2; ++t) ch_store_bf16(L + O_AAK, tr, tcb + t, qi, g, q[t]);
        }
        lds_barrier();
        {
            f32x4 m[2] = {z4, z4}, n1[2] = {z4, z4}, n2[2] = {z4, z4}, ry[2] = {z4, z4}, y1[2] = {z4, z4}, y2[2] = {z4, z4};
#pragma unroll
            for (int ks = 0; ks < 2; ++ks) {
                const bf16x8 aPt = ch_trread(L + O_KB, tr, ks, qi, g), aVt = ch_trread(L + O_V, tr, ks, qi, g), aQt = ch_trread(L + O_AAK, tr, ks, qi, g);
                const bf16x8 aRb = ch_rowread(L + O_ARB, tr, ks, qi, g), aRk = ch_rowread(L + O_ARK, tr, ks, qi, g);
#pragma unroll
                for (int t = 0; t < 2; ++t) {
                    const bf16x8 bBh = ch_trread(L + O_BH, tcb + t, ks, qi, g), bKh = ch_trread(L + O_KH, tcb + t, ks, qi, g);
                    const bf16x8 bP = ch_trread(L + O_KB, tcb + t, ks, qi, g), bV = ch_trread(L + O_V, tcb + t, ks, qi, g), bQ = ch_trread(L + O_AAK, tcb + t, ks, qi, g);
                    m[t] = MFMA_BF(aPt, bBh, m[t]); n1[t] = MFMA_BF(aVt, bKh, n1[t]); n2[t] = MFMA_BF(aQt, bBh, n2[t]);
                    ry[t] = MFMA_BF(aRb, bP, ry[t]); y1[t] = MFMA_BF(aRk, bV, y1[t]); y2[t] = MFMA_BF(aRb, bQ, y2[t]);
                }
            }
            const int lo = (16 * tr + 4 * g) * 64 + 16 * tcb + qi;
            float* Np = MN + (size_t)task * 2 * 4096 + 4096 + lo;
            bf16_t* MTh = (bf16_t*)(MN + (size_t)task * 2 * 4096); bf16_t* MTl = MTh + 4096;
            bf16_t* Rp = RY + (size_t)task * 4096 + lo;
            const LAS bf16_t* Rt = (const LAS bf16_t*)(L + O_RT + (16 * tr + 4 * g) * CS + (16 * tcb + qi) * 2);
            const int dstep = (dir == 0) ? AW : -AW;
            float* Yp = (float*)(ws + WS_Y) + (size_t)dir * MROWS * AW + (size_t)scan_row(dir, c * 64 + 16 * tr + 4 * g) * AW + head * 64 + 16 * tcb + qi;
#pragma unroll
            for (int t = 0; t < 2; ++t) {
#pragma unroll
                for (int jj = 0; jj < 4; ++jj) {
                    const bool dg = (16 * tr + 4 * g + jj) == (16 * (tcb + t) + qi);
                    m[t][jj] = (dg ? gL[16 * (tcb + t) + qi] : 0.f) - m[t][jj];
                    Np[jj * 64 + t * 16] = n1[t][jj] - n2[t][jj];
                    Rp[jj * 64 + t * 16] = f2bf(bf2f(Rt[jj * (CS / 2) + t * 16]) - ry[t][jj]);
                    Yp[jj * dstep + t * 16] = y1[t][jj] - y2[t][jj];
                }
                float hi_[4];
#pragma unroll
                for (int jj = 0; jj < 4; ++jj) hi_[jj] = bf2f(f2bf(m[t][jj]));
                u32x2 wh, wl; wh.x = cvt_pk_bf16(hi_[0], hi_[1]); wh.y = cvt_pk_bf16(hi_[2], hi_[3]);
                wl.x = cvt_pk_bf16(m[t][0] - hi_[0], m[t][1] - hi_[1]); wl.y = cvt_pk_bf16(m[t][2] - hi_[2], m[t][3] - hi_[3]);
                const int mo_ = (16 * (tcb + t) + qi) * 64 + 32 * (tr >> 1) + 8 * g + 4 * (tr & 1);
                *(u32x2*)(MTh + mo_) = wh; *(u32x2*)(MTl + mo_) = wl;
            }
        }
        lds_barrier();
    }
}

#undef RA_LOAD
constexpr int RB_BLOCKS = 32;
constexpr int RB_SLOT = 32768;
__device__ __forceinline__ void rwkvB_phase(const Frame& F) {
    if (F.bid >= RB_BLOCKS) return;
    unsigned char* ws = F.ws;
    bf16_t* SC = (bf16_t*)(ws + WS_SC);
    const int qi = F.lane & 15, g = F.lane >> 4, hd = F.bid, vt = F.wave & 3;
    const bool loader = F.wave >= 4;
    const __amdgpu_buffer_rsrc_t rM = __builtin_amdgcn_make_buffer_rsrc((void*)(ws + WS_MN), 0, 0x7ffffff0, 0x00020000);
    const unsigned lo_ = (unsigned)(F.lane * 16);
#define RB_DMA(c_) do { const int so_ = (hd * CH_NCH + (c_)) * RB_SLOT; LAS unsigned char* sb_ = F.lds + ((c_) & 3) * RB_SLOT; \
        _Pragma("unroll") for (int i = 0; i < 8; ++i) __builtin_amdgcn_raw_ptr_buffer_load_lds(rM, (LAS void*)(sb_ + (vt + 4 * i) * 1024), 16, lo_ + (unsigned)((vt + 4 * i) * 1024), so_, 0, 0); } while (0)
    __syncthreads();
    if (loader) { RB_DMA(0); RB_DMA(1); RB_DMA(2); asm volatile("s_waitcnt vmcnt(16)" ::: "memory"); }
    lds_barrier();
    f32x4 T[4];
#pragma unroll
    for (int kt = 0; kt < 4; ++kt) T[kt] = zero4v();
    for (int c = 0; c < CH_NCH; ++c) {
        if (loader) {
            if (c + 3 < CH_NCH) { RB_DMA(c + 3); asm volatile("s_waitcnt vmcnt(16)" ::: "memory"); }
            else asm volatile("s_waitcnt vmcnt(0)" ::: "memory");
        } else {
            const LAS unsigned char* sb = F.lds + (c & 3) * RB_SLOT;
            bf16_t* Sg = SC + (size_t)(hd * CH_NCH + c) * 4096 + (16 * vt + qi) * 64 + 4 * g;
            bf16x8 bh[2], bl[2];
#pragma unroll
            for (int ks = 0; ks < 2; ++ks) {
                u32x4 wh, wl;
#pragma unroll
                for (int h = 0; h < 2; ++h) {
                    const f32x4 x = T[2 * ks + h];
                    float xh[4];
#pragma unroll
                    for (int j = 0; j < 4; ++j) xh[j] = bf2f(f2bf(x[j]));
                    const unsigned h0 = cvt_pk_bf16(xh[0], xh[1]), h1 = cvt_pk_bf16(xh[2], xh[3]);
                    const unsigned l0 = cvt_pk_bf16(x[0] - xh[0], x[1] - xh[1]), l1 = cvt_pk_bf16(x[2] - xh[2], x[3] - xh[3]);
                    if (h == 0) { wh.x = h0; wh.y = h1; wl.x = l0; wl.y = l1; } else { wh.z = h0; wh.w = h1; wl.z = l0; wl.w = l1; }
                    u32x2 sv; sv.x = h0; sv.y = h1; *(u32x2*)(Sg + 16 * (2 * ks + h)) = sv;
                }
                bh[ks] = __builtin_bit_cast(bf16x8, wh); bl[ks] = __builtin_bit_cast(bf16x8, wl);
            }
#pragma unroll
            for (int kt = 0; kt < 4; ++kt) {
                f32x4 acc = *(const LAS f32x4*)(sb + 16384 + ((16 * vt + qi) * 64 + 16 * kt + 4 * g) * 4);
#pragma unroll
                for (int ks = 0; ks < 2; ++ks) {
                    const bf16x8 ah = *(const LAS bf16x8*)(sb + ((16 * kt + qi) * 64 + 32 * ks + 8 * g) * 2);
                    const bf16x8 al = *(const LAS bf16x8*)(sb + 8192 + ((16 * kt + qi) * 64 + 32 * ks + 8 * g) * 2);
                    acc = MFMA_BF(ah, bh[ks], acc); acc = MFMA_BF(ah, bl[ks], acc); acc = MFMA_BF(al, bh[ks], acc);
                }
                T[kt] = acc;
            }
        }
        lds_barrier();
    }
#undef RB_DMA
}

__device__ __forceinline__ void rwkvC_readout_phase(const Frame& F, int l) {
    unsigned char* ws = F.ws;
    const bf16_t* RY = (const bf16_t*)(ws + WS_RY); const bf16_t* SC = (const bf16_t*)(ws + WS_SC);
    const float* Rf = (const float*)(ws + WS_RF); const float* Kf = (const float*)(ws + WS_KF); const float* Vf = (const float*)(ws + WS_VF);
    const float* Z0 = (const float*)(ws + WS_AD); const float* Z1 = Z0 + (size_t)MROWS * AW;
    const float* Y0 = (const float*)(ws + WS_Y); const float* Y1 = Y0 + (size_t)MROWS * AW;
    const float* G = (const float*)(ws + WS_G);
    bf16_t* YC = (bf16_t*)(ws + WS_YCAT);
    const int qi = F.lane & 15, g = F.lane >> 4;
    for (int qtask = F.bid * 8 + F.wave; qtask < CH_NCH * 16 * 4; qtask += F.nb * 8) {
        const int task = qtask >> 2, tr = qtask & 3;
        const int rb = task >> 4, head = task & 15, R0 = rb * 64;
        const int cf = (R0 >= SEQ) ? (R0 - SEQ) / 64 : (R0 + CTXL) / 64, cb = (MROWS - 64 - R0) / 64;
        const int tf = (head * 2) * CH_NCH + cf, tb = (head * 2 + 1) * CH_NCH + cb;
        f32x4 y[1][4];
        {
            bf16x8 bS[4][2];
#pragma unroll
            for (int tc = 0; tc < 4; ++tc)
#pragma unroll
                for (int ks = 0; ks < 2; ++ks) bS[tc][ks] = *(const bf16x8*)(SC + (size_t)tf * 4096 + (16 * tc + qi) * 64 + 32 * ks + 8 * g);
            {
                const bf16_t* ap = RY + (size_t)tf * 4096 + (16 * tr + qi) * 64 + 8 * g;
                const bf16x8 a0 = *(const bf16x8*)ap, a1 = *(const bf16x8*)(ap + 32);
#pragma unroll
                for (int tc = 0; tc < 4; ++tc) { f32x4 acc = zero4v(); acc = MFMA_BF(a0, bS[tc][0], acc); y[0][tc] = MFMA_BF(a1, bS[tc][1], acc); }
            }
#pragma unroll
            for (int tc = 0; tc < 4; ++tc)
#pragma unroll
                for (int ks = 0; ks < 2; ++ks) bS[tc][ks] = *(const bf16x8*)(SC + (size_t)tb * 4096 + (16 * tc + qi) * 64 + 32 * ks + 8 * g);
            {
                const bf16_t* ap = RY + (size_t)tb * 4096 + (63 - (16 * tr + qi)) * 64 + 8 * g;
                const bf16x8 a0 = *(const bf16x8*)ap, a1 = *(const bf16x8*)(ap + 32);
#pragma unroll
                for (int tc = 0; tc < 4; ++tc) { f32x4 acc = y[0][tc]; acc = MFMA_BF(a0, bS[tc][0], acc); y[0][tc] = MFMA_BF(a1, bS[tc][1], acc); }
            }
        }
        const float* lng = F.in[I_LNG] + (size_t)l * AW + head * 64; const float* lnb = F.in[I_LNB] + (size_t)l * AW + head * 64;
        const float* ka = F.in[I_KA] + (size_t)l * AW + head * 64; const float* rk = F.in[I_RK] + (size_t)l * AW + head * 64;
        float lg[4], lb[4], kav[4], rkv[4];
#pragma unroll
        for (int tc = 0; tc < 4; ++tc) { lg[tc] = lng[16 * tc + qi]; lb[tc] = lnb[16 * tc + qi]; kav[tc] = ka[16 * tc + qi]; rkv[tc] = rk[16 * tc + qi]; }
        {
            float a_y0[4][4], a_y1[4][4], a_k[4][4], a_z0[4][4], a_z1[4][4], a_r[4][4], a_v[4][4], a_g[4][4];
#pragma unroll
            for (int jj = 0; jj < 4; ++jj) {
                const size_t o = (size_t)(R0 + 16 * tr + 4 * g + jj) * AW + head * 64 + qi;
#pragma unroll
                for (int tc = 0; tc < 4; ++tc) { a_y0[jj][tc] = Y0[o + 16 * tc]; a_y1[jj][tc] = Y1[o + 16 * tc]; a_k[jj][tc] = Kf[o + 16 * tc]; a_z0[jj][tc] = Z0[o + 16 * tc];
                    a_z1[jj][tc] = Z1[o + 16 * tc]; a_r[jj][tc] = Rf[o + 16 * tc]; a_v[jj][tc] = Vf[o + 16 * tc]; a_g[jj][tc] = G[o + 16 * tc]; }
            }
            asm volatile("" ::: "memory");
#pragma unroll
            for (int jj = 0; jj < 4; ++jj) {
                const int row = R0 + 16 * tr + 4 * g + jj;
                float yv[4], s1 = 0.f, bs = 0.f;
#pragma unroll
                for (int tc = 0; tc < 4; ++tc) {
                    yv[tc] = y[0][tc][jj] + a_y0[jj][tc] + a_y1[jj][tc]; s1 += yv[tc];
                    const float kmean = a_k[jj][tc] * (1.0f + (0.5f * (sigmoidf_(a_z0[jj][tc]) + sigmoidf_(a_z1[jj][tc])) - 1.0f) * kav[tc]);
                    bs += a_r[jj][tc] * kmean * rkv[tc];
                }
                s1 = dpp_allsum16(s1); bs = dpp_allsum16(bs);
                const float mu = s1 * (1.0f / 64.0f);
                float s2 = 0.f;
#pragma unroll
                for (int tc = 0; tc < 4; ++tc) { yv[tc] -= mu; s2 += yv[tc] * yv[tc]; }
                s2 = dpp_allsum16(s2);
                const float rstd = rsqrtf(s2 * (1.0f / 64.0f) + GN_EPS);
#pragma unroll
                for (int tc = 0; tc < 4; ++tc) {
                    const float outv = (yv[tc] * rstd * lg[tc] + lb[tc] + bs * a_v[jj][tc]) * a_g[jj][tc];
                    YC[(size_t)row * 3072 + head * 64 + 16 * tc + qi] = f2bf(outv);
                }
            }
        }
    }
}


#ifndef PROBE_PHASE
#define PROBE_PHASE -1
#endif
#define REP(k) for (int rep_ = 0; rep_ < ((PROBE_PHASE == (k)) ? 2 : 1); ++rep_)
constexpr int NPH = 12;
constexpr int PH_TOTAL = 2 + DEPTH * NPH;

__global__ void __launch_bounds__(NTHREADS, 2) fwd_kernel(Args args) {
    extern __shared__ __attribute__((aligned(16))) unsigned char lds_raw[];
    Frame F;
    F.lds = (LAS unsigned char*)lds_raw;
    F.tid = threadIdx.x; F.lane = F.tid & 63; F.wave = __builtin_amdgcn_readfirstlane(F.tid >> 6);
    F.bid = blockIdx.x; F.nb = gridDim.x;
    F.in = args.in; F.ws = args.ws; F.out = args.out;
    unsigned char* ws = args.ws;
    const int lo = args.ph_lo, hi = args.ph_hi;
    const bool multi = (hi - lo) > 1;
    volatile LAS unsigned* bst = (volatile LAS unsigned*)(F.lds + LDS_BAR_OFF);
    if (F.tid < 4) bst[F.tid] = 0u;
    __syncthreads();
    XcdBarrier bar; bar.bar = (unsigned*)(ws + WS_CTL); bar.x = 0; bar.st = bst;
    if (multi) bar = xcd_barrier_post((unsigned*)(ws + WS_CTL), bst);
#define IN(k) (lo <= (k) && (k) < hi)
#define FRESH() do { asm volatile("v_mbcnt_lo_u32_b32 %0, -1, 0\n\tv_mbcnt_hi_u32_b32 %0, -1, %0" : "=v"(F.lane)); asm volatile("" : "+s"(F.wave), "+s"(F.bid), "+s"(F.nb)); \
    F.tid = F.wave * 64 + F.lane; asm volatile("" : "+s"(F.ws), "+s"(F.out)); ws = F.ws; } while (0)
#define SEAM(k) do { if (IN(k) && IN((k) + 1)) { asm volatile("" : "+s"(bar.x)); xcd_barrier(bar); } } while (0)

    if (IN(0)) { FRESH(); p0_prologue(F); }
    SEAM(0);

    for (int l = 0; l < DEPTH; ++l) {
        const int pb = 1 + l * NPH;
        if (IN(pb + 0)) REP(0) { FRESH(); norm_phase(F, l, 0, (const float*)(ws + WS_P2), l > 0 ? 32 : 0); }
        SEAM(pb + 0);
        if (IN(pb + 1)) REP(1) { FRESH();
            pg8::Gemm g{(const bf16_t*)(ws + WS_H), (const bf16_t*)(ws + WS_WIN) + (size_t)l * IN_COLS * D, MROWS, IN_COLS, D, D, D};
            pg8::StaticOrder S; S.init(MROWS, IN_COLS, F.nb, F.bid);
            pg8::EpiBf16<0> E{(bf16_t*)(ws + WS_U), IN_COLS};
            pg8::gemm_phase(F.lds, g, S, E, F.tid);
        }
        SEAM(pb + 1);
        if (IN(pb + 2)) REP(2) { FRESH(); prep1_phase(F, l); }
        SEAM(pb + 2);
        if (IN(pb + 3)) REP(3) { FRESH();
            {
                pg8::Gemm g{(const bf16_t*)(ws + WS_LA), (const bf16_t*)(ws + WS_WLORA) + (size_t)l * 5120 * 256, 5 * MROWS, 5120, 256, 256, 256};
                pg8::LoraOrder S; S.init(F.nb, F.bid);
                pg8::EpiLora E{(float*)(ws + WS_WD), (const float*)(ws + WS_LBIAS) + (size_t)l * 5 * AW};
                pg8::gemm_phase(F.lds, g, S, E, F.tid);
            }
            FRESH();
            {
                pg8::Gemm g{(const bf16_t*)(ws + WS_QL), (const bf16_t*)(ws + WS_WUQ) + (size_t)l * 1536 * 512, MROWS, 1536, 512, 512, 512};
                pg8::StaticOrder S; S.init(MROWS, 1536, F.nb, F.bid);
                pg8::EpiBf16<0> E{(bf16_t*)(ws + WS_Q), 1536};
                pg8::gemm_phase(F.lds, g, S, E, F.tid);
            }
            FRESH();
            {
                pg8::Gemm g{(const bf16_t*)(ws + WS_KVL), (const bf16_t*)(ws + WS_WUKV) + (size_t)l * 2048 * 256, MROWS, 2048, 256, 256, 256};
                pg8::StaticOrder S; S.init(MROWS, 2048, F.nb, F.bid);
                pg8::EpiKV E{(bf16_t*)(ws + WS_KC), (bf16_t*)(ws + WS_VC)};
                pg8::gemm_phase(F.lds, g, S, E, F.tid);
            }
        }
        SEAM(pb + 3);
        if (IN(pb + 4)) REP(4) { FRESH(); rwkvA_phase(F, l); }
        SEAM(pb + 4);
        if (IN(pb + 5)) REP(5) { FRESH(); if (!(args.flags & 1)) rwkvB_phase(F); FRESH(); attn_phase(F, l, args.flags); }
        SEAM(pb + 5);
        if (IN(pb + 6)) REP(6) { FRESH(); rwkvC_readout_phase(F, l); }
        SEAM(pb + 6);
        if (IN(pb + 7)) REP(7) { FRESH();
            { pg8::Gemm g{(const bf16_t*)(ws + WS_YCAT), (const bf16_t*)(ws + WS_WB) + (size_t)l * D * 3072, SEQ, D, 3072, 3072, 3072};
              pg8::StaticOrder S; S.init(SEQ, D, F.nb, F.bid);
              pg8::EpiMerge E{(bf16_t*)(ws + WS_MRGB), (const bf16_t*)(ws + WS_U) + GATE_OFF};
              pg8::gemm_phase<pg8::EpiMerge, pg8::StaticOrder, 16>(F.lds, g, S, E, F.tid); }
            FRESH();
            if (l < DEPTH - 1)
            { pg8::Gemm g{(const bf16_t*)(ws + WS_YCAT) + (size_t)SEQ * 3072, (const bf16_t*)(ws + WS_WB) + (size_t)l * D * 3072, 3 * 256, D, 1024, 3072, 3072, 2048, -1, 2048};
              pg8::StaticOrder S; S.init(3 * 256, D, F.nb, F.nb - 1 - F.bid);
              pg8::EpiPartial<1> E{(float*)(ws + WS_PM), nullptr, (const bf16_t*)(ws + WS_U) + (size_t)SEQ * IN_COLS + GATE_OFF};
              pg8::gemm_phase(F.lds, g, S, E, F.tid); }
        }
        SEAM(pb + 7);
        if (IN(pb + 8)) REP(8) { FRESH();
            const float* mod = (const float*)(ws + WS_MOD) + (size_t)l * 2 * 6 * D;
            { pg8::Gemm g{(const bf16_t*)(ws + WS_MRGB), (const bf16_t*)(ws + WS_WO) + (size_t)l * D * D, SEQ, D, D, D, D};
              pg8::StaticOrder S; S.init(SEQ, D, F.nb, F.bid);
              pg8::EpiResid E{(float*)(ws + ((args.flags & 8) ? WS_Y : WS_X)), mod + 2 * D, mod + 6 * D + 2 * D};
              pg8::gemm_phase(F.lds, g, S, E, F.tid); }
            FRESH();
            {
                const int cu = F.nb - 1 - F.bid;
                if (cu < 64 && l < DEPTH - 1) {
                    pg8::StaticOrder S; S.init(8 * 256, D, F.nb, cu);
                    pg8::Unit u0; S.next(0, u0);
                    bf16_t* scr = (bf16_t*)(ws + WS_CSCR) + (size_t)cu * 65536;
                    const float* src = (const float*)(ws + WS_PM) + u0.pm * 256;
                    for (int i = F.tid; i < 256 * 64; i += NTHREADS) { const int r = i >> 6, c4 = (i & 63) * 4; f32x4 v = *(const f32x4*)(src + (size_t)r * D + c4);
#pragma unroll
                        for (int s = 1; s < 3; ++s) v += *(const f32x4*)(src + (size_t)s * CTXL * D + (size_t)r * D + c4);
                        u32x2 w; w.x = cvt_pk_bf16(v[0], v[1]); w.y = cvt_pk_bf16(v[2], v[3]); *(u32x2*)(scr + r * 256 + c4) = w; }
                    __builtin_amdgcn_fence(__ATOMIC_RELEASE, "agent"); asm volatile("s_waitcnt vmcnt(0)" ::: "memory"); __syncthreads();
                    __builtin_amdgcn_fence(__ATOMIC_ACQUIRE, "agent"); asm volatile("s_waitcnt vmcnt(0)" ::: "memory");
                    pg8::Gemm g{scr, (const bf16_t*)(ws + WS_WO) + (size_t)l * D * D, 8 * 256, D, 256, 256, D, 0, -1, 512};
                    pg8::EpiPartial<0> E{(float*)(ws + WS_PO), mod + 6 * D + 2 * D, nullptr};
                    pg8::gemm_phase(F.lds, g, S, E, F.tid);
                }
            }
        }
        SEAM(pb + 8);
        if (IN(pb + 9)) REP(9) { FRESH(); norm_phase(F, l, 1, (const float*)(ws + WS_PO), l < DEPTH - 1 ? 8 : 0); }
        SEAM(pb + 9);
        if (IN(pb + 10)) REP(10) { FRESH();
            const int mrows = (l < DEPTH - 1) ? MROWS : SEQ;
            pg8::Gemm g{(const bf16_t*)(ws + WS_H), (const bf16_t*)(ws + WS_W1) + (size_t)l * DFF * D, mrows, DFF, D, D, D};
            pg8::StaticOrder S; S.init(mrows, DFF, F.nb, F.bid);
            pg8::EpiBf16<1> E{(bf16_t*)(ws + WS_U), DFF};
            pg8::gemm_phase(F.lds, g, S, E, F.tid);
        }
        SEAM(pb + 10);
        if (IN(pb + 11)) REP(11) { FRESH();
            const float* mod = (const float*)(ws + WS_MOD) + (size_t)l * 2 * 6 * D;
            { pg8::Gemm g{(const bf16_t*)(ws + WS_U), (const bf16_t*)(ws + WS_W2) + (size_t)l * D * DFF, SEQ, D, DFF, DFF, DFF};
              pg8::StaticOrder S; S.init(SEQ, D, F.nb, F.bid);
              pg8::EpiResid E{(float*)(ws + ((args.flags & 8) ? WS_Y : WS_X)), mod + 5 * D, mod + 6 * D + 5 * D};
              pg8::gemm_phase(F.lds, g, S, E, F.tid); }
            FRESH();
            if (l < DEPTH - 1)
            { pg8::Gemm g{(const bf16_t*)(ws + WS_U) + (size_t)SEQ * DFF, (const bf16_t*)(ws + WS_W2) + (size_t)l * D * DFF, 32 * 256, D, 256, DFF, DFF, 512, -1, 512};
              pg8::StaticOrder S; S.init(32 * 256, D, F.nb, F.nb - 1 - F.bid);
              pg8::EpiPartial<0> E{(float*)(ws + WS_P2), mod + 6 * D + 5 * D, nullptr};
              pg8::gemm_phase(F.lds, g, S, E, F.tid); }
        }
        SEAM(pb + 11);
    }
    if (IN(PH_TOTAL - 1)) { FRESH(); final_norm_phase(F); }
#undef IN
#undef SEAM
}

#ifndef HOST_PROBE_FLAGS
#define HOST_PROBE_FLAGS 0
#endif
#ifndef HOST_PROBE_PHASE
#define HOST_PROBE_PHASE -1
#endif
#ifndef N_LAUNCH_MODE
#define N_LAUNCH_MODE 1
#endif
extern "C" void kernel_launch(void* const* d_in, const int* in_sizes, int n_in, void* d_out, int out_size, void* d_ws, size_t ws_size, hipStream_t stream) {
    static int grid = 0;
    if (grid == 0) {
        if (n_in != 30 || out_size != SEQ * D || ws_size < WS_END) { fprintf(stderr, "kernel_launch: unexpected shapes (n_in %d out %d ws %zu need %zu)\n", n_in, out_size, ws_size, (size_t)WS_END); grid = -1; return; }
        int dev = 0, cus = 0, per_cu = 0;
        if (hipGetDevice(&dev) != hipSuccess || hipDeviceGetAttribute(&cus, hipDeviceAttributeMultiprocessorCount, dev) != hipSuccess) { grid = -1; return; }
        if (hipFuncSetAttribute((const void*)fwd_kernel, hipFuncAttributeMaxDynamicSharedMemorySize, LDS_BYTES) != hipSuccess) { fprintf(stderr, "kernel_launch: hipFuncSetAttribute failed\n"); grid = -1; return; }
        if (hipOccupancyMaxActiveBlocksPerMultiprocessor(&per_cu, (const void*)fwd_kernel, NTHREADS, LDS_BYTES) != hipSuccess || per_cu < 1) { fprintf(stderr, "kernel_launch: occupancy query says %d\n", per_cu); (void)hipGetLastError(); grid = -1; return; }
        grid = cus;
    }
    if (grid < 0) return;
    (void)hipMemsetAsync((char*)d_ws + WS_CTL, 0, CTL_BYTES, stream);
    Args a{};
    for (int i = 0; i < 30; ++i) a.in[i] = (const float*)d_in[i];
    a.out = (float*)d_out; a.ws = (unsigned char*)d_ws;
#if N_LAUNCH_MODE == 1
    a.ph_lo = 0; a.ph_hi = PH_TOTAL;
    hipLaunchKernelGGL(fwd_kernel, dim3(grid), dim3(NTHREADS), LDS_BYTES, stream, a);
#else
    for (int p = 0; p < PH_TOTAL; ++p) { a.ph_lo = p; a.ph_hi = p + 1;
        const int reps = ((p >= 1 && p < PH_TOTAL - 1 && ((p - 1) % NPH) == HOST_PROBE_PHASE) || (p == 0 && HOST_PROBE_PHASE == 100)) ? 2 : 1;
        for (int r = 0; r < reps; ++r) { a.flags = (r == 1) ? HOST_PROBE_FLAGS : 0; hipLaunchKernelGGL(fwd_kernel, dim3(grid), dim3(NTHREADS), LDS_BYTES, stream, a); } }
#endif
}
```

Baseline: 9.340 ms.

## Split MLA attention across RWKV phase, lazy softmax rescale, parallel context norm

Several changes at once. Part of the MLA attention for 32 blocks now runs inside the RWKV chunk phase, with its softmax state spilled to a new workspace buffer and resumed later. The online softmax pre-scales Q, seeds scores with -m, and only rescales when a tile's max exceeds a threshold. The K/V DMA is interleaved with the MFMA loop. Context-row norm partial sums are reduced across waves through LDS, the partial merge for the output projection is done by all blocks with a counter barrier, and MLA/rope loads and the final norm rows are prefetched. This adds complexity and a threshold-based rescale whose numerical safety relies on bounded score growth.

```diff
diff --git a/kernel.hip b/kernel.hip
--- a/kernel.hip
+++ b/kernel.hip
@@ -60,7 +60,8 @@
 constexpr size_t WS_PO = WS_PM + (size_t)12 * CTXL * D * 4;
 constexpr size_t WS_P2 = WS_PO + (size_t)8 * CTXL * D * 4;
 static_assert(WS_P2 + (size_t)32 * CTXL * D * 4 <= WS_RY, "partial slabs must fit the MN buffer");
-constexpr size_t WS_END = al256(WS_CSCR + (size_t)64 * 65536 * 2);
+constexpr size_t WS_MLAST = al256(WS_CSCR + (size_t)64 * 65536 * 2);
+constexpr size_t WS_END = al256(WS_MLAST + (size_t)32 * 8 * 66 * 64 * 4);
 static_assert(WS_KF == WS_RF + (size_t)MROWS * AW * 4, "MRG alias needs r|k contiguous");
 
 constexpr int LDS_BYTES = 147456;
@@ -565,38 +566,73 @@
     const float* g = F.in[which ? I_NMLPG : I_NMIXG] + (size_t)l * D;
     const float* mod = (const float*)(F.ws + WS_MOD) + (size_t)l * 2 * 6 * D;
     f32x4 ga[8], sh[8];
+    for (int c = F.bid; c < CTXL; c += F.nb) {
+        LAS float* lp = (LAS float*)F.lds;
+        float* xr = X + (size_t)(SEQ + c) * D;
+        f32x4 v[8];
+        if (F.wave == 0) {
+#pragma unroll
+            for (int i = 0; i < 8; ++i) v[i] = *(const f32x4*)(xr + i * 256 + F.lane * 4);
+        } else {
+            const f32x4 z = zero4v();
+#pragma unroll
+            for (int i = 0; i < 8; ++i) v[i] = z;
+        }
+        const float* pp = parts + (size_t)c * D + F.lane * 4;
+        for (int s = F.wave; s < nparts; s += 16) {
+            const int s1 = s + 8; const bool two = s1 < nparts;
+            f32x4 t[2][8];
+#pragma unroll
+            for (int i = 0; i < 8; ++i) { t[0][i] = *(const f32x4*)(pp + (size_t)s * CTXL * D + i * 256); t[1][i] = two ? *(const f32x4*)(pp + (size_t)s1 * CTXL * D + i * 256) : zero4v(); }
+#pragma unroll
+            for (int i = 0; i < 8; ++i) v[i] += t[0][i] + t[1][i];
+        }
+#pragma unroll
+        for (int i = 0; i < 8; ++i) *(LAS f32x4*)(lp + F.wave * D + i * 256 + F.lane * 4) = v[i];
+        __syncthreads();
+        if (F.wave == 0) {
+            const float* m = mod + 6 * D + which * 3 * D;
+#pragma unroll
+            for (int i = 0; i < 8; ++i) { const int cc = i * 256 + F.lane * 4; ga[i] = *(const f32x4*)(g + cc) * (*(const f32x4*)(m + D + cc) + 1.0f); sh[i] = *(const f32x4*)(m + cc); }
+            float ss = 0.f;
+#pragma unroll
+            for (int i = 0; i < 8; ++i) {
+#pragma unroll
+                for (int w = 1; w < 8; ++w) v[i] += *(const LAS f32x4*)(lp + w * D + i * 256 + F.lane * 4);
+                ss += v[i][0] * v[i][0] + v[i][1] * v[i][1] + v[i][2] * v[i][2] + v[i][3] * v[i][3];
+            }
+            if (nparts > 0) {
+#pragma unroll
+                for (int i = 0; i < 8; ++i) *(f32x4*)(xr + i * 256 + F.lane * 4) = v[i];
+            }
+            ss = wave_sum(ss, F.lane);
+            const float rstd = rsqrtf(ss * (1.0f / D) + RMS_EPS);
+#pragma unroll
+            for (int i = 0; i < 8; ++i) {
+                const f32x4 h = (v[i] * rstd) * ga[i] + sh[i];
+                u32x2 w; w.x = cvt_pk_bf16(h[0], h[1]); w.y = cvt_pk_bf16(h[2], h[3]);
+                *(u32x2*)(H + (size_t)(SEQ + c) * D + i * 256 + F.lane * 4) = w;
+            }
+        }
+        __syncthreads();
+    }
 #pragma unroll
     for (int i = 0; i < 8; ++i) { const int c = i * 256 + F.lane * 4; const float* m = mod + which * 3 * D;
         ga[i] = *(const f32x4*)(g + c) * (*(const f32x4*)(m + D + c) + 1.0f); sh[i] = *(const f32x4*)(m + c); }
-    bool ctxp = false;
     const int row0 = F.bid * 8 + F.wave, rstep = F.nb * 8;
     f32x4 nx[8];
-    if (row0 < MROWS) {
+    if (row0 < SEQ) {
 #pragma unroll
         for (int i = 0; i < 8; ++i) nx[i] = *(const f32x4*)(X + (size_t)row0 * D + i * 256 + F.lane * 4);
     }
-    for (int row = row0; row < MROWS; row += rstep) {
+    for (int row = row0; row < SEQ; row += rstep) {
         float* xr = X + (size_t)row * D;
         f32x4 v[8]; float ss = 0.f;
 #pragma unroll
         for (int i = 0; i < 8; ++i) v[i] = nx[i];
-        if (row + rstep < MROWS) {
+        if (row + rstep < SEQ) {
 #pragma unroll
             for (int i = 0; i < 8; ++i) nx[i] = *(const f32x4*)(xr + (size_t)rstep * D + i * 256 + F.lane * 4);
-        }
-        if (row >= SEQ) {
-            if (!ctxp) { ctxp = true; const float* m = mod + 6 * D + which * 3 * D;
-#pragma unroll
-                for (int i = 0; i < 8; ++i) { const int c = i * 256 + F.lane * 4; ga[i] = *(const f32x4*)(g + c) * (*(const f32x4*)(m + D + c) + 1.0f); sh[i] = *(const f32x4*)(m + c); } }
-            if (nparts > 0) {
-                const float* pp = parts + (size_t)(row - SEQ) * D + F.lane * 4;
-                for (int s = 0; s < nparts; ++s) {
-#pragma unroll
-                    for (int i = 0; i < 8; ++i) v[i] += *(const f32x4*)(pp + (size_t)s * CTXL * D + i * 256);
-                }
-#pragma unroll
-                for (int i = 0; i < 8; ++i) *(f32x4*)(xr + i * 256 + F.lane * 4) = v[i];
-            }
         }
 #pragma unroll
         for (int i = 0; i < 8; ++i) ss += v[i][0] * v[i][0] + v[i][1] * v[i][1] + v[i][2] * v[i][2] + v[i][3] * v[i][3];
@@ -613,11 +649,23 @@
 
 __device__ __forceinline__ void final_norm_phase(const Frame& F) {
     const float* X = (const float*)(F.ws + WS_X); const float* g = F.in[I_FNG];
-    for (int row = F.bid * 8 + F.wave; row < SEQ; row += F.nb * 8) {
+    const int frow0 = F.bid * 8 + F.wave, fstep = F.nb * 8;
+    f32x4 nx[8];
+    if (frow0 < SEQ) {
+#pragma unroll
+        for (int i = 0; i < 8; ++i) nx[i] = *(const f32x4*)(X + (size_t)frow0 * D + i * 256 + F.lane * 4);
+    }
+    for (int row = frow0; row < SEQ; row += fstep) {
         const float* xr = X + (size_t)row * D;
         f32x4 v[8]; float ss = 0.f;
 #pragma unroll
-        for (int i = 0; i < 8; ++i) { v[i] = *(const f32x4*)(xr + i * 256 + F.lane * 4); ss += v[i][0] * v[i][0] + v[i][1] * v[i][1] + v[i][2] * v[i][2] + v[i][3] * v[i][3]; }
+        for (int i = 0; i < 8; ++i) v[i] = nx[i];
+        if (row + fstep < SEQ) {
+#pragma unroll
+            for (int i = 0; i < 8; ++i) nx[i] = *(const f32x4*)(xr + (size_t)fstep * D + i * 256 + F.lane * 4);
+        }
+#pragma unroll
+        for (int i = 0; i < 8; ++i) ss += v[i][0] * v[i][0] + v[i][1] * v[i][1] + v[i][2] * v[i][2] + v[i][3] * v[i][3];
         ss = wave_sum(ss, F.lane);
         const float rstd = rsqrtf(ss * (1.0f / D) + RMS_EPS);
 #pragma unroll
@@ -650,6 +698,12 @@
             wp_[it] = hp ? *(const u32x4*)(uc - IN_COLS + col) : zero4;
             wn_[it] = hn ? *(const u32x4*)(uc + IN_COLS + col) : zero4;
         }
+        u32x4 xq_ = zero4, yk_ = zero4;
+        if (F.lane < 56) xq_ = *(const u32x4*)(uc + MLA_OFF + F.lane * 8);
+        if (F.lane < 16) yk_ = *(const u32x4*)(uc + MLA_OFF + QLORA + F.lane * 8);
+        const bf16_t xv_ = uc[MLA_OFF + QLORA + KVLORA + F.lane];
+        float cs_ = 1.f, sn_ = 0.f;
+        if (lat) { const int ai = (F.lane < 32 ? 0 : 16) + (F.lane & 15); const float* rp = rope + ((size_t)row * 32 + ai) * 2; cs_ = rp[0]; sn_ = rp[1]; }
         asm volatile("" ::: "memory");
 #pragma unroll
         for (int it = 0; it < 8; ++it) {
@@ -682,7 +736,7 @@
         }
         {
             float x[8]; float ss = 0.f;
-            if (F.lane < 56) { unpack8(*(const u32x4*)(uc + MLA_OFF + F.lane * 8), x);
+            if (F.lane < 56) { unpack8(xq_, x);
 #pragma unroll
                 for (int j = 0; j < 8; ++j) ss += x[j] * x[j]; }
             ss = wave_sum(ss, F.lane);
@@ -693,7 +747,7 @@
                 *(u32x4*)(QL + (size_t)row * 512 + F.lane * 8) = pack8(x);
             }
             float y[8]; float s2 = 0.f;
-            if (F.lane < 16) { unpack8(*(const u32x4*)(uc + MLA_OFF + QLORA + F.lane * 8), y);
+            if (F.lane < 16) { unpack8(yk_, y);
 #pragma unroll
                 for (int j = 0; j < 8; ++j) s2 += y[j] * y[j]; }
             s2 = wave_sum(s2, F.lane);
@@ -705,14 +759,10 @@
             }
         }
         {
-            const float xv = bf2f(uc[MLA_OFF + QLORA + KVLORA + F.lane]);
+            const float xv = bf2f(xv_);
             const float pv = shx(xv, 16, F.lane);
             float o = xv;
-            if (lat) {
-                const int ai = (F.lane < 32 ? 0 : 16) + (F.lane & 15);
-                const float cs = rope[((size_t)row * 32 + ai) * 2], sn = rope[((size_t)row * 32 + ai) * 2 + 1];
-                o = ((F.lane & 16) == 0) ? (xv * cs - pv * sn) : (pv * sn + xv * cs);
-            }
+            if (lat) o = ((F.lane & 16) == 0) ? (xv * cs_ - pv * sn_) : (pv * sn_ + xv * cs_);
             const bf16_t ob = f2bf(o);
 #pragma unroll
             for (int hh = 0; hh < 8; ++hh) KC[(size_t)row * 1536 + hh * 192 + 128 + F.lane] = ob;
@@ -789,12 +839,15 @@
 }
 
 typedef float f32x16 __attribute__((ext_vector_type(16)));
-constexpr int MA_KSTR = 400, MA_VSTR = 288, MA_KBUF = 64 * MA_KSTR, MA_VBUF = 64 * MA_VSTR;
+constexpr int MA_KSTR = 400, MA_VSTR = 320, MA_KBUF = 64 * MA_KSTR, MA_VBUF = 64 * MA_VSTR;
 constexpr int MA_K_OFF = 0, MA_V_OFF = 3 * MA_KBUF;
 static_assert(MA_V_OFF + 3 * MA_VBUF <= LDS_BAR_OFF - 64, "MLA LDS map");
 #define MFMA32(a, b, c) __builtin_amdgcn_mfma_f32_32x32x16_bf16(a, b, c, 0, 0, 0)
-
-__device__ __forceinline__ void mla_unit(const Frame& F, int h, int q0, int key0, int ntiles) {
+constexpr int RB_BLOCKS = 32;
+constexpr int MLA_SPLIT = 66;
+constexpr int RA_BTASKS = 6;
+
+__device__ __forceinline__ void mla_unit(const Frame& F, int h, int q0, int key0, int ntiles, int mode, int su) {
     unsigned char* ws = F.ws;
     const bf16_t* Q = (const bf16_t*)(ws + WS_Q); const bf16_t* KC = (const bf16_t*)(ws + WS_KC); const bf16_t* VC = (const bf16_t*)(ws + WS_VC);
     const float* rope = (const float*)(ws + WS_ROPE);
@@ -805,7 +858,10 @@
     {
         const bf16_t* qp = Q + (size_t)qr * 1536 + h * QHD;
 #pragma unroll
-        for (int ks = 0; ks < 8; ++ks) Qf[ks] = *(const bf16x8*)(qp + 16 * ks + 8 * hh);
+        for (int ks = 0; ks < 8; ++ks) { float x[8]; unpack8(*(const u32x4*)(qp + 16 * ks + 8 * hh), x);
+#pragma unroll
+            for (int j = 0; j < 8; ++j) x[j] *= SC;
+            Qf[ks] = __builtin_bit_cast(bf16x8, pack8(x)); }
 #pragma unroll
         for (int ks = 8; ks < 12; ++ks) {
             const int d0 = 16 * ks + 8 * hh;
@@ -815,9 +871,12 @@
                 float xo[8], xp[8], o[8]; unpack8(own, xo); unpack8(par, xp);
                 const float* rp = rope + ((size_t)qr * 32 + ((ks - 8) >> 1) * 16 + 8 * hh) * 2;
 #pragma unroll
-                for (int j = 0; j < 8; ++j) { const float cs = rp[2 * j], sn = rp[2 * j + 1]; o[j] = (ks & 1) ? (xp[j] * sn + xo[j] * cs) : (xo[j] * cs - xp[j] * sn); }
+                for (int j = 0; j < 8; ++j) { const float cs = rp[2 * j], sn = rp[2 * j + 1]; o[j] = SC * ((ks & 1) ? (xp[j] * sn + xo[j] * cs) : (xo[j] * cs - xp[j] * sn)); }
                 Qf[ks] = __builtin_bit_cast(bf16x8, pack8(o));
-            } else Qf[ks] = __builtin_bit_cast(bf16x8, own);
+            } else { float x[8]; unpack8(own, x);
+#pragma unroll
+                for (int j = 0; j < 8; ++j) x[j] *= SC;
+                Qf[ks] = __builtin_bit_cast(bf16x8, pack8(x)); }
         }
     }
     f32x16 O[4];
@@ -825,21 +884,28 @@
     for (int dt = 0; dt < 4; ++dt) { const f32x4 z = zero4v();
 #pragma unroll
         for (int r = 0; r < 16; ++r) O[dt][r] = z[r & 3]; }
-    float m = NEG_BIG, l = 0.f;
+    float m = 0.f, l = 0.f;
+    float* stp = (float*)(ws + WS_MLAST) + ((size_t)(su * 8 + F.wave) * 66) * 64 + F.lane;
+    if (mode == 2) { m = stp[0]; l = stp[64];
+#pragma unroll
+        for (int dt = 0; dt < 4; ++dt)
+#pragma unroll
+            for (int r = 0; r < 16; ++r) O[dt][r] = stp[(2 + dt * 16 + r) * 64]; }
+    const int tfirst = (mode == 2) ? -1 : 0;
     unsigned ko[4], vo[3];
 #pragma unroll
     for (int i = 0; i < 4; ++i) { const int sl = ((i < 3) ? (F.wave + 8 * i) : 24) * 64 + F.lane, key = sl / 25, part = sl - key * 25;
         ko[i] = (unsigned)((key0 + key) * 1536 + h * 192 + ((part < 24) ? part : 0) * 8) * 2u; }
 #pragma unroll
-    for (int i = 0; i < 3; ++i) { const int sl = ((i < 2) ? (F.wave + 8 * i) : (16 + (F.wave & 1))) * 64 + F.lane, key = sl / 18, part = sl - key * 18;
+    for (int i = 0; i < 3; ++i) { const int sl = ((i < 2) ? (F.wave + 8 * i) : (16 + (F.wave & 3))) * 64 + F.lane, key = sl / 20, part = sl - key * 20;
         vo[i] = (unsigned)((key0 + key) * 1024 + h * 128 + ((part < 16) ? part : 0) * 8) * 2u; }
     const __amdgpu_buffer_rsrc_t rK = __builtin_amdgcn_make_buffer_rsrc((void*)KC, 0, 0x7ffffff0, 0x00020000), rV = __builtin_amdgcn_make_buffer_rsrc((void*)VC, 0, 0x7ffffff0, 0x00020000);
 #define MLA_DMA(t_, slot_) do { const int ks_ = (t_) * (64 * 1536 * 2), vs_ = (t_) * (64 * 1024 * 2); \
         LAS unsigned char* kb_ = F.lds + MA_K_OFF + (slot_) * MA_KBUF; LAS unsigned char* vb_ = F.lds + MA_V_OFF + (slot_) * MA_VBUF; \
         _Pragma("unroll") for (int i = 0; i < 3; ++i) __builtin_amdgcn_raw_ptr_buffer_load_lds(rK, (LAS void*)(kb_ + (F.wave + 8 * i) * 1024), 16, ko[i], ks_, 0, 0); \
-        if (F.wave == 6) __builtin_amdgcn_raw_ptr_buffer_load_lds(rK, (LAS void*)(kb_ + 24 * 1024), 16, ko[3], ks_, 0, 0); \
+        if (F.wave == 0) __builtin_amdgcn_raw_ptr_buffer_load_lds(rK, (LAS void*)(kb_ + 24 * 1024), 16, ko[3], ks_, 0, 0); \
         _Pragma("unroll") for (int i = 0; i < 2; ++i) __builtin_amdgcn_raw_ptr_buffer_load_lds(rV, (LAS void*)(vb_ + (F.wave + 8 * i) * 1024), 16, vo[i], vs_, 0, 0); \
-        if (F.wave == 4 || F.wave == 5) __builtin_amdgcn_raw_ptr_buffer_load_lds(rV, (LAS void*)(vb_ + (16 + (F.wave & 1)) * 1024), 16, vo[2], vs_, 0, 0); } while (0)
+        if (F.wave >= 4) __builtin_amdgcn_raw_ptr_buffer_load_lds(rV, (LAS void*)(vb_ + (16 + (F.wave & 3)) * 1024), 16, vo[2], vs_, 0, 0); } while (0)
     __syncthreads();
     MLA_DMA(0, 0); MLA_DMA(1, 1);
     asm volatile("s_waitcnt vmcnt(0)" ::: "memory");
@@ -849,35 +915,45 @@
     f32x16 sA[2], sB[2];
     {   const LAS unsigned char* kb = F.lds + MA_K_OFF + krd;
 #pragma unroll
-        for (int kt = 0; kt < 2; ++kt) { { const f32x4 z = zero4v();
-#pragma unroll
-            for (int r = 0; r < 16; ++r) sA[kt][r] = z[r & 3]; }
+        for (int kt = 0; kt < 2; ++kt) { { const float nm = -m;
+#pragma unroll
+            for (int r = 0; r < 16; ++r) sA[kt][r] = nm; }
 #pragma unroll
             for (int ks = 0; ks < 12; ++ks) { const bf16x8 kf = *(const LAS bf16x8*)(kb + kt * 32 * MA_KSTR + ks * 32); sA[kt] = MFMA32(kf, Qf[ks], sA[kt]); } } }
     int c0 = 0, c1 = 1, c2 = 2;
     static_assert(((SEQ + CTXL) / 64) % 2 == 0, "tile loop is unrolled by two");
 #define MLA_KOFF(i_) (((i_) / 12) * 32 * MA_KSTR + ((i_) % 12) * 32)
 #define MLA_STEP(s, sn, t) do { \
-        if ((t) + 2 < ntiles) MLA_DMA((t) + 2, c2); \
+        const int tl_ = ((t) + 2 < ntiles) ? (t) + 2 : ntiles - 1;                               \
+        const int ks_ = tl_ * (64 * 1536 * 2), vs_ = tl_ * (64 * 1024 * 2); \
+        LAS unsigned char* kd_ = F.lds + MA_K_OFF + c2 * MA_KBUF; LAS unsigned char* vd_ = F.lds + MA_V_OFF + c2 * MA_VBUF; \
+        if (F.wave == 0) __builtin_amdgcn_raw_ptr_buffer_load_lds(rK, (LAS void*)(kd_ + 24 * 1024), 16, ko[3], ks_, 0, 0); \
+        if (F.wave >= 4) __builtin_amdgcn_raw_ptr_buffer_load_lds(rV, (LAS void*)(vd_ + (16 + (F.wave & 3)) * 1024), 16, vo[2], vs_, 0, 0); \
         const LAS unsigned char* kb = F.lds + MA_K_OFF + c1 * MA_KBUF + krd; \
         const LAS unsigned char* vb = F.lds + MA_V_OFF + c0 * MA_VBUF + vrd; \
         bf16x8 kq[3]; kq[0] = *(const LAS bf16x8*)(kb + MLA_KOFF(0)); kq[1] = *(const LAS bf16x8*)(kb + MLA_KOFF(1)); \
-        f32x16 zc; { const f32x4 z = zero4v(); _Pragma("unroll") for (int r = 0; r < 16; ++r) zc[r] = z[r & 3]; } \
-        float mx = s[0][0], mn = 0.f, alpha = 1.f, sum = 0.f; \
+        f32x16 nc; { const float nm = -m; _Pragma("unroll") for (int r = 0; r < 16; ++r) nc[r] = nm; }     \
+        float mx = s[0][0], alpha = 1.f, delta = 0.f, sum = 0.f; bool resc = false; \
         u32x4 Pw[2][2]; \
         _Pragma("unroll") for (int i = 0; i < 24; ++i) { \
             if (i + 2 < 24) kq[(i + 2) % 3] = *(const LAS bf16x8*)(kb + MLA_KOFF(i + 2)); \
-            sn[i / 12] = MFMA32(kq[i % 3], Qf[i % 12], (i % 12 == 0) ? zc : sn[i / 12]);                      \
+            sn[i / 12] = MFMA32(kq[i % 3], Qf[i % 12], (i % 12 == 0) ? nc : sn[i / 12]);                      \
+            if (i < 3) __builtin_amdgcn_raw_ptr_buffer_load_lds(rK, (LAS void*)(kd_ + (F.wave + 8 * i) * 1024), 16, ko[i], ks_, 0, 0); \
+            if (i == 3 || i == 5) __builtin_amdgcn_raw_ptr_buffer_load_lds(rV, (LAS void*)(vd_ + (F.wave + 8 * (i == 5)) * 1024), 16, vo[i == 5], vs_, 0, 0); \
             if (i < 4) { _Pragma("unroll") for (int r = 0; r < 8; ++r) mx = fmaxf(mx, s[i >> 1][8 * (i & 1) + r]); } \
             else if (i == 4) { const auto q2 = __builtin_amdgcn_permlane32_swap(__float_as_uint(mx), __float_as_uint(mx), false, false); mx = fmaxf(__uint_as_float(q2[0]), __uint_as_float(q2[1])); \
-                mn = fmaxf(m, mx * SC); alpha = fexp2(m - mn); m = mn; } \
+                  \
+                resc = (__builtin_amdgcn_ballot_w64(mx > 8.0f) != 0ull) || ((t) == tfirst); \
+                if (resc) { delta = ((t) == tfirst) ? mx : fmaxf(mx, 0.f); alpha = ((t) == tfirst) ? 1.f : fexp2(-delta); m += delta; l *= alpha; \
+                    _Pragma("unroll") for (int kt = 0; kt < 2; ++kt) _Pragma("unroll") for (int r = 0; r < 16; ++r) s[kt][r] -= delta; } } \
             else if (i < 21) { const int j = i - 5, kt = j >> 3, r0 = 2 * (j & 7); \
-                const float p0 = fexp2(__builtin_fmaf(s[kt][r0], SC, -mn)), p1 = fexp2(__builtin_fmaf(s[kt][r0 + 1], SC, -mn)); sum += p0 + p1; \
-                Pw[kt][(j & 7) >> 2][j & 3] = cvt_pk_bf16(p0, p1); \
-                _Pragma("unroll") for (int r = 0; r < 4; ++r) O[j >> 2][4 * (j & 3) + r] *= alpha; } \
-            else if (i == 21) { l = l * alpha + sum; asm volatile("" : "+v"(l)); } \
+                const float p0 = fexp2(s[kt][r0]), p1 = fexp2(s[kt][r0 + 1]); sum += p0 + p1; \
+                Pw[kt][(j & 7) >> 2][j & 3] = cvt_pk_bf16(p0, p1); } \
+            else if (i == 21) { l += sum; asm volatile("" : "+v"(l)); } \
             __builtin_amdgcn_sched_barrier(0); \
         } \
+        if (resc) { _Pragma("unroll") for (int dt = 0; dt < 4; ++dt) O[dt] = O[dt] * alpha; \
+            _Pragma("unroll") for (int kt = 0; kt < 2; ++kt) _Pragma("unroll") for (int r = 0; r < 16; ++r) sn[kt][r] -= delta; }         \
           \
         _Pragma("unroll") for (int kt = 0; kt < 2; ++kt) \
             _Pragma("unroll") for (int s2 = 0; s2 < 2; ++s2) \
@@ -891,7 +967,12 @@
 #undef MLA_STEP
 #undef MLA_KOFF
 #undef MLA_DMA
-    {
+    if (mode == 1) { stp[0] = m; stp[64] = l;
+#pragma unroll
+        for (int dt = 0; dt < 4; ++dt)
+#pragma unroll
+            for (int r = 0; r < 16; ++r) stp[(2 + dt * 16 + r) * 64] = O[dt][r];
+    } else {
         float lt = l;
         { const auto q2 = __builtin_amdgcn_permlane32_swap(__float_as_uint(lt), __float_as_uint(lt), false, false); lt = __uint_as_float(q2[0]) + __uint_as_float(q2[1]); }
         const float inv = 1.0f / lt;
@@ -1011,8 +1092,9 @@
 
 __device__ __forceinline__ void attn_phase(const Frame& F, int l, int flags) {
     if (!(flags & 2)) {
-        for (int u = F.bid; u < 256; u += F.nb) mla_unit(F, u & 7, (u >> 3) * 256, 0, MROWS / 64);
-        for (int v = F.nb - 1 - F.bid; v < 8; v += F.nb) mla_unit(F, v, SEQ, SEQ, CTXL / 64);
+        { const int u = F.bid; if (u < 256) { const bool rs = (u < RB_BLOCKS) && (F.nb == 256);
+            mla_unit(F, u & 7, (u >> 3) * 256, rs ? 64 * MLA_SPLIT : 0, rs ? MROWS / 64 - MLA_SPLIT : MROWS / 64, rs ? 2 : 0, u); } }
+        for (int v = F.nb - 1 - F.bid; v < 8; v += F.nb) mla_unit(F, v, SEQ, SEQ, CTXL / 64, 0, 0);
     }
     if (!(flags & 4)) {
         unsigned* q = (unsigned*)(F.ws + WS_CTL) + 8192 + l * 64;
@@ -1065,8 +1147,14 @@
         const float* kp_ = Kf + o0_; const float* vp_ = Vf + o0_; const float* rp_ = Rf + o0_; \
         const float* zw_ = (const float*)(ws + WS_WD) + (size_t)dir_ * MROWS * AW + o0_; const float* za_ = (const float*)(ws + WS_AD) + (size_t)dir_ * MROWS * AW + o0_; \
         _Pragma("unroll") for (int e = 0; e < 8; ++e) { pk_[e] = kp_[e * ds_]; pv_[e] = vp_[e * ds_]; pr_[e] = rp_[e * ds_]; pza_[e] = za_[e * ds_]; pzw_[e] = zw_[e * ds_]; } } while (0)
-    if (F.bid < CH_NTASK) RA_LOAD(F.bid);
-    for (int task = F.bid; task < CH_NTASK; task += F.nb) {
+    constexpr int RA_NONB = 256 - RB_BLOCKS, RA_NT0 = CH_NTASK - RB_BLOCKS * RA_BTASKS;
+    static_assert(RA_NT0 % RA_NONB == 0, "chunk task split");
+    const bool split = (F.nb == 256);
+    int t0 = F.bid, tstride = F.nb, tend = CH_NTASK;
+    if (split) { if (F.bid < RB_BLOCKS) { t0 = RA_NT0 + F.bid; tstride = RB_BLOCKS; } else { t0 = F.bid - RB_BLOCKS; tstride = RA_NONB; tend = RA_NT0; } }
+    if (split && F.bid < RB_BLOCKS) { mla_unit(F, F.bid & 7, (F.bid >> 3) * 256, 0, MLA_SPLIT, 1, F.bid); __syncthreads(); }
+    if (t0 < tend) RA_LOAD(t0);
+    for (int task = t0; task < tend; task += tstride) {
         const f32x4 z4 = zero4v();
         const int hd = task / CH_NCH, c = task - hd * CH_NCH, head = hd >> 1, dir = hd & 1;
         const int ch = head * 64 + F.lane;
@@ -1088,7 +1176,7 @@
                 run += lw_[e]; cl_[e] = run;
                 *(LAS bf16_t*)(L + O_V + i * CS + F.lane * 2) = f2bf(pv_[e]);
             }
-            if (task + F.nb < CH_NTASK) RA_LOAD(task + F.nb);
+            if (task + tstride < tend) RA_LOAD(task + tstride);
             tot[F.wave * 64 + F.lane] = run;
             lds_barrier();
             float off = 0.f, all = 0.f;
@@ -1240,7 +1328,6 @@
 }
 
 #undef RA_LOAD
-constexpr int RB_BLOCKS = 32;
 constexpr int RB_SLOT = 32768;
 __device__ __forceinline__ void rwkvB_phase(const Frame& F) {
     if (F.bid >= RB_BLOCKS) return;
@@ -1467,6 +1554,18 @@
         SEAM(pb + 7);
         if (IN(pb + 8)) REP(8) { FRESH();
             const float* mod = (const float*)(ws + WS_MOD) + (size_t)l * 2 * 6 * D;
+            bf16_t* MC = (bf16_t*)(ws + WS_CSCR);
+            unsigned* cnt = (unsigned*)(ws + WS_CTL) + 8192 + 512 + l * 64;
+            if (l < DEPTH - 1) {
+                const float* src = (const float*)(ws + WS_PM);
+                for (int i = F.bid * NTHREADS + F.tid; i < CTXL * (D / 4); i += F.nb * NTHREADS) {
+                    const f32x4 a = *(const f32x4*)(src + (size_t)i * 4), b = *(const f32x4*)(src + (size_t)CTXL * D + (size_t)i * 4), c = *(const f32x4*)(src + (size_t)2 * CTXL * D + (size_t)i * 4);
+                    const f32x4 x = (a + b) + c;
+                    u32x2 w; w.x = cvt_pk_bf16(x[0], x[1]); w.y = cvt_pk_bf16(x[2], x[3]); *(u32x2*)(MC + (size_t)i * 4) = w; }
+                asm volatile("s_waitcnt vmcnt(0)" ::: "memory");
+                __syncthreads();
+                if (F.tid == 0) { __builtin_amdgcn_fence(__ATOMIC_RELEASE, "agent"); asm volatile("s_waitcnt vmcnt(0)" ::: "memory"); (void)xb_add(cnt, 1u); }
+            }
             { pg8::Gemm g{(const bf16_t*)(ws + WS_MRGB), (const bf16_t*)(ws + WS_WO) + (size_t)l * D * D, SEQ, D, D, D, D};
               pg8::StaticOrder S; S.init(SEQ, D, F.nb, F.bid);
               pg8::EpiResid E{(float*)(ws + ((args.flags & 8) ? WS_Y : WS_X)), mod + 2 * D, mod + 6 * D + 2 * D};
@@ -1475,17 +1574,11 @@
             {
                 const int cu = F.nb - 1 - F.bid;
                 if (cu < 64 && l < DEPTH - 1) {
+                    __syncthreads();
+                    if (F.tid == 0) { unsigned* barw = (unsigned*)(ws + WS_CTL); XB_SPIN(xb_ld(cnt) < (unsigned)F.nb, barw); __builtin_amdgcn_fence(__ATOMIC_ACQUIRE, "agent"); asm volatile("s_waitcnt vmcnt(0)" ::: "memory"); }
+                    __syncthreads();
                     pg8::StaticOrder S; S.init(8 * 256, D, F.nb, cu);
-                    pg8::Unit u0; S.next(0, u0);
-                    bf16_t* scr = (bf16_t*)(ws + WS_CSCR) + (size_t)cu * 65536;
-                    const float* src = (const float*)(ws + WS_PM) + u0.pm * 256;
-                    for (int i = F.tid; i < 256 * 64; i += NTHREADS) { const int r = i >> 6, c4 = (i & 63) * 4; f32x4 v = *(const f32x4*)(src + (size_t)r * D + c4);
-#pragma unroll
-                        for (int s = 1; s < 3; ++s) v += *(const f32x4*)(src + (size_t)s * CTXL * D + (size_t)r * D + c4);
-                        u32x2 w; w.x = cvt_pk_bf16(v[0], v[1]); w.y = cvt_pk_bf16(v[2], v[3]); *(u32x2*)(scr + r * 256 + c4) = w; }
-                    __builtin_amdgcn_fence(__ATOMIC_RELEASE, "agent"); asm volatile("s_waitcnt vmcnt(0)" ::: "memory"); __syncthreads();
-                    __builtin_amdgcn_fence(__ATOMIC_ACQUIRE, "agent"); asm volatile("s_waitcnt vmcnt(0)" ::: "memory");
-                    pg8::Gemm g{scr, (const bf16_t*)(ws + WS_WO) + (size_t)l * D * D, 8 * 256, D, 256, 256, D, 0, -1, 512};
+                    pg8::Gemm g{MC, (const bf16_t*)(ws + WS_WO) + (size_t)l * D * D, 8 * 256, D, 256, D, D, 512, -1, 512};
                     pg8::EpiPartial<0> E{(float*)(ws + WS_PO), mod + 6 * D + 2 * D, nullptr};
                     pg8::gemm_phase(F.lds, g, S, E, F.tid);
                 }
```

Result: faster. 8.772 ms (-6.1%).
